# Optimization experiments

Measured on AMD Instinct MI355X. Metric: run time of the kernel, lower is better.

Reference implementation:

```python
"""Two-layer interleaved hybrid backbone for a diffusion / flow-matching generator over latent tokens.

Layer i uses token mixer (i mod 2): 0 = multi-head latent attention (low-rank compressed KV, decoupled
rotary key, 2-D axial rotary positions over the latent grid), 1 = bidirectional S5 diagonal complex
state-space layer (associative scan per direction, ZOH discretisation, GELU + GLU). Each mixer branch is
widened Mamba-style with a SiLU gate path (no separate channel mixer). Context tokens form an un-noised
prefix through the same weights, modulated by c_ctx, and read only context tokens; latent tokens read
context + latent tokens.

Inputs:  x (BATCH, SEQ, D_MODEL), c (BATCH, D_MODEL), ctx (BATCH, CTX_LEN, D_MODEL), c_ctx (D_MODEL,),
         plus per-layer parameters.
Output:  latent stream (BATCH, SEQ, D_MODEL) after a final RMSNorm.
"""
import math
import jax
import jax.numpy as jnp
from jax import lax

D_MODEL = 1024
BATCH = 8
SEQ = 2048
DEPTH = 2

GRID_W = 64
CTX_LEN = 256
N_MIXERS = 2
N_MLA_LAYERS = (DEPTH + N_MIXERS - 1) // N_MIXERS
N_S5_LAYERS = DEPTH // N_MIXERS
EPS = 1e-6

MLA_HEADS = 16
QK_NOPE_DIM = 64
QK_ROPE_DIM = 32
V_HEAD_DIM = 64
Q_LORA_RANK = 256
KV_LORA_RANK = 128
MLA_WIDTH = MLA_HEADS * V_HEAD_DIM
QK_DIM = QK_NOPE_DIM + QK_ROPE_DIM
SOFTMAX_SCALE = QK_DIM ** -0.5
ROPE_THETA = 10000.0
Q_BLOCK = 128
MLA_IN_WIDTH = Q_LORA_RANK + KV_LORA_RANK + QK_ROPE_DIM + MLA_WIDTH

S5_WIDTH = D_MODEL
S5_GROUP = 16
S5_GROUPS = S5_WIDTH // S5_GROUP
S5_STATE = 64
DT_MIN = 0.001
DT_MAX = 0.1


def rmsnorm(x, g):
    xf = x.astype(jnp.float32)
    y = xf * lax.rsqrt(jnp.mean(xf * xf, axis=-1, keepdims=True) + EPS)
    return (y * g.astype(jnp.float32)).astype(x.dtype)


def grid_positions(L):
    rows = L // GRID_W
    row = jnp.repeat(jnp.arange(rows, dtype=jnp.int32), GRID_W)
    col = jnp.tile(jnp.arange(GRID_W, dtype=jnp.int32), rows)
    return row, col


def rope_1d(x, pos):
    d = x.shape[-1]
    inv = 1.0 / (ROPE_THETA ** (jnp.arange(0, d, 2, dtype=jnp.float32) / d))
    ang = pos.astype(jnp.float32)[:, None] * inv[None, :]
    cos = jnp.cos(ang)[:, None, :].astype(x.dtype)
    sin = jnp.sin(ang)[:, None, :].astype(x.dtype)
    x1, x2 = x[..., : d // 2], x[..., d // 2:]
    return jnp.concatenate([x1 * cos - x2 * sin, x1 * sin + x2 * cos], axis=-1)


def axial_rope(x, row, col):
    h = x.shape[-1] // 2
    return jnp.concatenate([rope_1d(x[..., :h], row), rope_1d(x[..., h:], col)], axis=-1)


def mla_project(h, w_in, q_norm, w_uq, kv_norm, w_ukv):
    B_, L, _ = h.shape
    p = h @ w_in
    o1 = Q_LORA_RANK
    o2 = o1 + KV_LORA_RANK
    o3 = o2 + QK_ROPE_DIM
    cq, ckv, kr, z = p[..., :o1], p[..., o1:o2], p[..., o2:o3], p[..., o3:]
    q = (rmsnorm(cq, q_norm) @ w_uq).reshape(B_, L, MLA_HEADS, QK_DIM)
    kv = (rmsnorm(ckv, kv_norm) @ w_ukv).reshape(B_, L, MLA_HEADS, QK_NOPE_DIM + V_HEAD_DIM)
    q_nope, q_rope = q[..., :QK_NOPE_DIM], q[..., QK_NOPE_DIM:]
    k_nope, v = kv[..., :QK_NOPE_DIM], kv[..., QK_NOPE_DIM:]
    return q_nope, q_rope, k_nope, kr[:, :, None, :], v, z


def mla_keys(k_nope, kr):
    kr_b = jnp.broadcast_to(kr, k_nope.shape[:-1] + (QK_ROPE_DIM,))
    return jnp.concatenate([k_nope, kr_b], axis=-1)


def attend(q, k, v):
    s = jnp.einsum('bqhd,bkhd->bhqk', q.astype(jnp.float32), k.astype(jnp.float32)) * SOFTMAX_SCALE
    p = jax.nn.softmax(s, axis=-1)
    return jnp.einsum('bhqk,bkhd->bqhd', p, v.astype(jnp.float32)).astype(v.dtype)


def mla_mixer(h_lat, h_ctx, need_ctx, w_in, q_norm, w_uq, kv_norm, w_ukv, w_out):
    B_, L, _ = h_lat.shape
    Lc = h_ctx.shape[1]
    row, col = grid_positions(L)
    qn_l, qr_l, kn_l, kr_l, v_l, z_l = mla_project(h_lat, w_in, q_norm, w_uq, kv_norm, w_ukv)
    qn_c, qr_c, kn_c, kr_c, v_c, z_c = mla_project(h_ctx, w_in, q_norm, w_uq, kv_norm, w_ukv)
    q_lat = jnp.concatenate([qn_l, axial_rope(qr_l, row, col)], axis=-1)
    k_lat = mla_keys(kn_l, axial_rope(kr_l, row, col))
    k_ctx = mla_keys(kn_c, kr_c)
    k_all = jnp.concatenate([k_ctx, k_lat], axis=1)
    v_all = jnp.concatenate([v_c, v_l], axis=1)
    nb = L // Q_BLOCK
    qb = jnp.transpose(q_lat.reshape(B_, nb, Q_BLOCK, MLA_HEADS, QK_DIM), (1, 0, 2, 3, 4))
    ob = lax.map(lambda qq: attend(qq, k_all, v_all), qb)
    o_lat = jnp.transpose(ob, (1, 0, 2, 3, 4)).reshape(B_, L, MLA_WIDTH)
    out_lat = (o_lat * jax.nn.silu(z_l)) @ w_out
    out_ctx = None
    if need_ctx:
        q_ctx = jnp.concatenate([qn_c, qr_c], axis=-1)
        o_ctx = attend(q_ctx, k_ctx, v_c).reshape(B_, Lc, MLA_WIDTH)
        out_ctx = (o_ctx * jax.nn.silu(z_c)) @ w_out
    return out_lat, out_ctx


def s5_discretise(a_re, a_im, log_step, b_re, b_im):
    dt = jnp.exp(log_step.astype(jnp.float32))[:, None]
    ar = a_re.astype(jnp.float32)
    ai = a_im.astype(jnp.float32)
    mag = jnp.exp(ar * dt)
    lb_re = mag * jnp.cos(ai * dt)
    lb_im = mag * jnp.sin(ai * dt)
    den = ar * ar + ai * ai
    nr = lb_re - 1.0
    f_re = ((nr * ar + lb_im * ai) / den)[..., None]
    f_im = ((lb_im * ar - nr * ai) / den)[..., None]
    br = b_re.astype(jnp.float32)
    bi = b_im.astype(jnp.float32)
    bb_re = f_re * br - f_im * bi
    bb_im = f_re * bi + f_im * br
    return lb_re, lb_im, bb_re, bb_im


def linear_recurrence_combine(e1, e2):
    a1r, a1i, b1r, b1i = e1
    a2r, a2i, b2r, b2i = e2
    return (a2r * a1r - a2i * a1i,
            a2r * a1i + a2i * a1r,
            a2r * b1r - a2i * b1i + b2r,
            a2r * b1i + a2i * b1r + b2i)


def s5_scan(u, disc, c_re, c_im, s0, reverse):
    lb_re, lb_im, bb_re, bb_im = disc
    L = u.shape[1]
    bu_re = jnp.einsum('blgc,gpc->blgp', u, bb_re)
    bu_im = jnp.einsum('blgc,gpc->blgp', u, bb_im)
    if s0 is not None:
        s0r, s0i = s0
        idx = L - 1 if reverse else 0
        bu_re = bu_re.at[:, idx].add(lb_re * s0r - lb_im * s0i)
        bu_im = bu_im.at[:, idx].add(lb_re * s0i + lb_im * s0r)
    a_re = jnp.broadcast_to(lb_re, (1, L) + lb_re.shape)
    a_im = jnp.broadcast_to(lb_im, (1, L) + lb_im.shape)
    _, _, s_re, s_im = lax.associative_scan(
        linear_recurrence_combine, (a_re, a_im, bu_re, bu_im), reverse=reverse, axis=1)
    y = (jnp.einsum('blgp,gcp->blgc', s_re, c_re.astype(jnp.float32))
         - jnp.einsum('blgp,gcp->blgc', s_im, c_im.astype(jnp.float32)))
    fin = (s_re[:, 0], s_im[:, 0]) if reverse else (s_re[:, -1], s_im[:, -1])
    return y, fin


def s5_finish(y_ssm, u, z, d, w_glu, b_glu, w_out):
    B_, L, _ = u.shape
    y = y_ssm.reshape(B_, L, S5_WIDTH) + d.astype(jnp.float32) * u.astype(jnp.float32)
    y = jax.nn.gelu(y).astype(u.dtype)
    y = y * jax.nn.sigmoid(y @ w_glu + b_glu)
    return (y * jax.nn.silu(z)) @ w_out


def s5_mixer(h_lat, h_ctx, need_ctx, w_in, a_re, a_im, log_step, b_re, b_im, c_re, c_im,
             d, w_glu, b_glu, w_out):
    B_, L, _ = h_lat.shape
    Lc = h_ctx.shape[1]
    p_l = h_lat @ w_in
    p_c = h_ctx @ w_in
    u_l, z_l = p_l[..., :S5_WIDTH], p_l[..., S5_WIDTH:]
    u_c, z_c = p_c[..., :S5_WIDTH], p_c[..., S5_WIDTH:]
    g_l = u_l.astype(jnp.float32).reshape(B_, L, S5_GROUPS, S5_GROUP)
    g_c = u_c.astype(jnp.float32).reshape(B_, Lc, S5_GROUPS, S5_GROUP)
    y_l = jnp.zeros_like(g_l)
    y_c = jnp.zeros_like(g_c)
    for k, rev in enumerate((False, True)):
        disc = s5_discretise(a_re[k], a_im[k], log_step[k], b_re[k], b_im[k])
        yc_k, s_fin = s5_scan(g_c, disc, c_re[k], c_im[k], None, rev)
        yl_k, _ = s5_scan(g_l, disc, c_re[k], c_im[k], s_fin, rev)
        y_l = y_l + yl_k
        y_c = y_c + yc_k
    out_lat = s5_finish(y_l, u_l, z_l, d, w_glu, b_glu, w_out)
    out_ctx = s5_finish(y_c, u_c, z_c, d, w_glu, b_glu, w_out) if need_ctx else None
    return out_lat, out_ctx


def setup_inputs(seed: int = 0) -> dict:
    key = jax.random.key(seed)
    ks = jax.random.split(key, 32)

    def nrm(k, shape, scale):
        return jax.random.normal(k, shape, jnp.float32) * scale

    D, E = D_MODEL, MLA_WIDTH
    G, P, CH = S5_GROUPS, S5_STATE, S5_GROUP
    a_im_base = jnp.pi * jnp.arange(P, dtype=jnp.float32)
    return {
        'x': nrm(ks[0], (BATCH, SEQ, D), 1.0),
        'c': nrm(ks[1], (BATCH, D), 1.0),
        'ctx': nrm(ks[2], (BATCH, CTX_LEN, D), 1.0),
        'c_ctx': nrm(ks[3], (D,), 1.0),
        'ada_w': nrm(ks[4], (DEPTH, D, 3 * D), 0.5 * D ** -0.5),
        'ada_b': nrm(ks[5], (DEPTH, 3 * D), 0.01),
        'norm_g': 1.0 + nrm(ks[6], (DEPTH, D), 0.01),
        'mla_w_in': nrm(ks[7], (N_MLA_LAYERS, D, MLA_IN_WIDTH), D ** -0.5),
        'mla_q_norm': 1.0 + nrm(ks[8], (N_MLA_LAYERS, Q_LORA_RANK), 0.01),
        'mla_w_uq': nrm(ks[9], (N_MLA_LAYERS, Q_LORA_RANK, MLA_HEADS * QK_DIM), Q_LORA_RANK ** -0.5),
        'mla_kv_norm': 1.0 + nrm(ks[10], (N_MLA_LAYERS, KV_LORA_RANK), 0.01),
        'mla_w_ukv': nrm(ks[11], (N_MLA_LAYERS, KV_LORA_RANK, MLA_HEADS * (QK_NOPE_DIM + V_HEAD_DIM)),
                         KV_LORA_RANK ** -0.5),
        'mla_w_out': nrm(ks[12], (N_MLA_LAYERS, E, D), E ** -0.5),
        's5_w_in': nrm(ks[13], (N_S5_LAYERS, D, 2 * S5_WIDTH), D ** -0.5),
        's5_a_re': -0.5 + nrm(ks[14], (N_S5_LAYERS, 2, G, P), 0.01),
        's5_a_im': a_im_base + nrm(ks[15], (N_S5_LAYERS, 2, G, P), 0.01),
        's5_log_step': jax.random.uniform(ks[16], (N_S5_LAYERS, 2, G), jnp.float32,
                                          math.log(DT_MIN), math.log(DT_MAX)),
        's5_b_re': nrm(ks[17], (N_S5_LAYERS, 2, G, P, CH), (2 * CH) ** -0.5),
        's5_b_im': nrm(ks[18], (N_S5_LAYERS, 2, G, P, CH), (2 * CH) ** -0.5),
        's5_c_re': nrm(ks[19], (N_S5_LAYERS, 2, G, CH, P), P ** -0.5),
        's5_c_im': nrm(ks[20], (N_S5_LAYERS, 2, G, CH, P), P ** -0.5),
        's5_d': nrm(ks[21], (N_S5_LAYERS, S5_WIDTH), 1.0),
        's5_w_glu': nrm(ks[22], (N_S5_LAYERS, S5_WIDTH, S5_WIDTH), S5_WIDTH ** -0.5),
        's5_b_glu': nrm(ks[23], (N_S5_LAYERS, S5_WIDTH), 0.01),
        's5_w_out': nrm(ks[24], (N_S5_LAYERS, S5_WIDTH, D), S5_WIDTH ** -0.5),
        'final_g': 1.0 + nrm(ks[25], (D,), 0.01),
    }


def reference(x, c, ctx, c_ctx, ada_w, ada_b, norm_g,
              mla_w_in, mla_q_norm, mla_w_uq, mla_kv_norm, mla_w_ukv, mla_w_out,
              s5_w_in, s5_a_re, s5_a_im, s5_log_step, s5_b_re, s5_b_im, s5_c_re, s5_c_im,
              s5_d, s5_w_glu, s5_b_glu, s5_w_out, final_g):
    silu_c = jax.nn.silu(c)
    silu_cc = jax.nn.silu(c_ctx)
    for i in range(DEPTH):
        need_ctx = i < DEPTH - 1
        mod_l = silu_c @ ada_w[i] + ada_b[i]
        mod_c = silu_cc @ ada_w[i] + ada_b[i]
        sh_l, sc_l, gt_l = jnp.split(mod_l, 3, axis=-1)
        sh_c, sc_c, gt_c = jnp.split(mod_c, 3, axis=-1)
        h_l = rmsnorm(x, norm_g[i]) * (1.0 + sc_l[:, None, :]) + sh_l[:, None, :]
        h_c = rmsnorm(ctx, norm_g[i]) * (1.0 + sc_c) + sh_c
        j = i // N_MIXERS
        if i % N_MIXERS == 0:
            o_l, o_c = mla_mixer(h_l, h_c, need_ctx, mla_w_in[j], mla_q_norm[j], mla_w_uq[j],
                                 mla_kv_norm[j], mla_w_ukv[j], mla_w_out[j])
        else:
            o_l, o_c = s5_mixer(h_l, h_c, need_ctx, s5_w_in[j], s5_a_re[j], s5_a_im[j],
                                s5_log_step[j], s5_b_re[j], s5_b_im[j], s5_c_re[j], s5_c_im[j],
                                s5_d[j], s5_w_glu[j], s5_b_glu[j], s5_w_out[j])
        x = x + gt_l[:, None, :] * o_l
        if need_ctx:
            ctx = ctx + gt_c * o_c
    return rmsnorm(x, final_g)
```

## Files before the change

kernel.hip:

```cpp
#include <hip/hip_runtime.h>
#include <hip/hip_cooperative_groups.h>
#include <cstdio>
namespace cg = cooperative_groups;
#ifndef DUP
#define DUP 0
#endif
#ifndef USE_NAIVE
#define USE_NAIVE 0
#endif
#ifndef SINGLE_LAUNCH
#define SINGLE_LAUNCH 1
#endif

#define DI __device__ __forceinline__
typedef unsigned short bfr;

constexpr int D = 1024, NB = 8, SEQ = 2048, LC = 256, LALL = 2304;
constexpr int TOK = NB * LALL;
constexpr int NLAT = NB * SEQ;
constexpr int NH = 16, DQK = 96, DV = 64;
constexpr int NIN0 = 1440, NIN1 = 2048;
constexpr float EPS = 1e-6f;
constexpr float QSCALE = 0.10206207261596577f * 1.4426950408889634f;
constexpr int TC = 32;
constexpr int NCH = LALL / TC;
constexpr int NCHL = SEQ / TC;

enum { I_X = 0, I_C, I_CTX, I_CCTX, I_ADAW, I_ADAB, I_NORMG, I_WIN0, I_QNORM, I_WUQ, I_KVNORM, I_WUKV, I_WOUT0,
       I_WIN1, I_ARE, I_AIM, I_LOGSTEP, I_BRE, I_BIM, I_CRE, I_CIM, I_S5D, I_WGLU, I_BGLU, I_WOUT1, I_FINALG, N_INPUTS };

constexpr size_t al256(size_t x) { return (x + 255) & ~(size_t)255; }
constexpr size_t O_WT_IN0 = 0;
constexpr size_t O_WT_UQ = O_WT_IN0 + al256((size_t)NIN0 * 1024 * 2);
constexpr size_t O_WT_UKV = O_WT_UQ + al256((size_t)1536 * 256 * 2);
constexpr size_t O_WT_OUT0 = O_WT_UKV + al256((size_t)2048 * 128 * 2);
constexpr size_t O_WT_IN1 = O_WT_OUT0 + al256((size_t)1024 * 1024 * 2);
constexpr size_t O_WT_GLU = O_WT_IN1 + al256((size_t)2048 * 1024 * 2);
constexpr size_t O_WT_OUT1 = O_WT_GLU + al256((size_t)1024 * 1024 * 2);
constexpr size_t O_MOD = O_WT_OUT1 + al256((size_t)1024 * 1024 * 2);
constexpr size_t O_RS0 = O_MOD + al256((size_t)2 * 9 * 3072 * 4);
constexpr size_t O_PART1 = O_RS0 + al256((size_t)TOK * 4);
constexpr size_t O_PART2 = O_PART1 + al256((size_t)16 * TOK * 4);
constexpr size_t O_X1CTX = O_PART2 + al256((size_t)16 * NLAT * 4);
constexpr size_t O_KTAB = O_X1CTX + al256((size_t)NB * LC * 1024 * 4);
constexpr size_t O_WST = O_KTAB + al256((size_t)64 * 63 * 256 * 2);
constexpr size_t O_VOP = O_WST + al256((size_t)64 * 256 * 512 * 2);
constexpr size_t O_BAR = O_VOP + al256((size_t)64 * 512 * 256 * 2);
constexpr size_t BAR_BYTES = 3456 * 4;
constexpr size_t O_LAYER = O_BAR + al256(BAR_BYTES);
constexpr size_t O_PC = O_LAYER;
constexpr size_t O_SZ0 = O_PC + al256((size_t)TOK * 384 * 2);
constexpr size_t O_K = O_SZ0 + al256((size_t)TOK * 1024 * 2);
constexpr size_t O_VT = O_K + al256((size_t)NB * NH * LALL * 64 * 2);
constexpr size_t O_OG = O_VT + al256((size_t)NB * NH * DV * LALL * 2);
constexpr size_t O_KR = O_OG + al256((size_t)TOK * 1024 * 2);
constexpr size_t O_END0 = O_KR + al256((size_t)TOK * 32 * 2);
constexpr size_t O_U2 = O_LAYER;
constexpr size_t O_SZ1 = O_U2 + al256((size_t)64 * TOK * 16 * 2);
constexpr size_t O_SLOC = O_SZ1 + al256((size_t)NLAT * 1024 * 2);
constexpr size_t O_SIN = O_SLOC + al256((size_t)64 * (NB * NCH) * 256 * 4);
constexpr size_t O_YG = O_SIN + al256((size_t)64 * (NB * NCHL) * 256 * 2);
constexpr size_t O_END1 = O_YG + al256((size_t)NLAT * 1024 * 2);
constexpr size_t O_Y2 = O_SLOC;
constexpr size_t WS_NEED = (O_END0 > O_END1 ? O_END0 : O_END1);
static_assert(WS_NEED <= (size_t)256 * 1024 * 1024, "workspace too large");
static_assert((size_t)NB * NH * LALL * DQK * 2 <= (size_t)NLAT * 1024 * 4, "Q does not fit d_out");

struct Params {
  const float* in[N_INPUTS];
  float* out;
  char* ws;
  int prog[32];
  int nprog;
  int pad;
};

DI bfr f2bf(float x) {
  unsigned u = __float_as_uint(x);
  u += 0x7fffu + ((u >> 16) & 1u);
  return (bfr)(u >> 16);
}
typedef __bf16 bf2_t __attribute__((ext_vector_type(2)));
typedef float f2_t __attribute__((ext_vector_type(2)));
DI unsigned pk2(float a, float b) {
  f2_t v = {a, b};
  bf2_t r = __builtin_convertvector(v, bf2_t);
  return __builtin_bit_cast(unsigned, r);
}
DI int opaque_tid() {
  int t = threadIdx.x;
  asm volatile("" : "+v"(t));
  return t;
}
DI float bf2f(bfr b) { return __uint_as_float(((unsigned)b) << 16); }
DI float silu_f(float v) { return v / (1.f + __expf(-v)); }
DI float sigmoid_f(float v) { return 1.f / (1.f + __expf(-v)); }
DI float gelu_tanh(float v) {
  float u = 0.7978845608028654f * (v + 0.044715f * v * v * v);
  return 0.5f * v * (1.f + tanhf(u));
}
DI float wave_sum(float v) {
#pragma unroll
  for (int o = 32; o > 0; o >>= 1) v += __shfl_xor(v, o);
  return v;
}
DI float wave_max(float v) {
#pragma unroll
  for (int o = 32; o > 0; o >>= 1) v = fmaxf(v, __shfl_xor(v, o));
  return v;
}
DI const float* xrow0(const Params& p, int tok) {
  int b = tok / LALL, pos = tok - b * LALL;
  return pos < LC ? p.in[I_CTX] + ((size_t)(b * LC + pos)) * D : p.in[I_X] + ((size_t)(b * SEQ + pos - LC)) * D;
}
DI float* xrow1(const Params& p, int tok) {
  int b = tok / LALL, pos = tok - b * LALL;
  return pos < LC ? (float*)(p.ws + O_X1CTX) + ((size_t)(b * LC + pos)) * D : p.out + ((size_t)(b * SEQ + pos - LC)) * D;
}
DI const float* modrow(const Params& p, int layer, int tok) {
  int b = tok / LALL, pos = tok - b * LALL;
  int r = pos < LC ? 8 : b;
  return (const float*)(p.ws + O_MOD) + ((size_t)(layer * 9 + r)) * 3072;
}
DI void rope_cs(int fi, int posv, float& cs, float& sn) {
  float inv = __builtin_amdgcn_exp2f(-(float)fi * (13.287712379549449f / 8.f));
  float rev = (float)posv * inv * 0.15915494309189535f;
  rev -= floorf(rev);
  sn = __builtin_amdgcn_sinf(rev);
  cs = __builtin_amdgcn_cosf(rev);
}
DI float rope_apply(int j, float v, float vp, int lpos) {
  int posv = (j & 16) ? (lpos & 63) : (lpos >> 6);
  float cs, sn;
  rope_cs(j & 7, posv, cs, sn);
  return (j & 8) ? (vp * sn + v * cs) : (v * cs - vp * sn);
}

DI void s5_disc(const Params& p, int dir, int g, int pp, double& dt, double& ar, double& ai, float& fr, float& fi) {
  dt = exp((double)p.in[I_LOGSTEP][dir * 64 + g]);
  ar = (double)p.in[I_ARE][(dir * 64 + g) * 64 + pp];
  ai = (double)p.in[I_AIM][(dir * 64 + g) * 64 + pp];
  double mag = exp(ar * dt);
  double a = ai * dt;
  a -= 6.283185307179586 * rint(a * 0.15915494309189535);
  float sn, cs;
  sincosf((float)a, &sn, &cs);
  double lr = mag * (double)cs, li = mag * (double)sn;
  double den = ar * ar + ai * ai, nr = lr - 1.0;
  fr = (float)((nr * ar + li * ai) / den);
  fi = (float)((li * ar - nr * ai) / den);
}
DI void s5_pow(double dt, double ar, double ai, int k, float& wr, float& wi) {
  double mag = exp(ar * dt * (double)k);
  double a = ai * dt * (double)k;
  a -= 6.283185307179586 * rint(a * 0.15915494309189535);
  float sn, cs;
  sincosf((float)a, &sn, &cs);
  wr = (float)mag * cs;
  wi = (float)mag * sn;
}

enum { PH_PREP = 0, PH_N1, PH_N2, PH_N3, PH_N4, PH_N4B, PH_N5, PH_N6A, PH_N6B, PH_N9, PH_N10, PH_N10B, PH_FINAL,
       PH_O1, PH_O2, PH_O3, PH_O4, PH_O5, PH_O6, PH_O7, PH_O8, PH_O9, PH_O10, PH_COUNT };

constexpr int SMEM_BYTES = 48 * 1024;


DI void prep_transpose(const Params& p, int widx, int tile, char* smem) {
  const int tidx_ = opaque_tid();
  int K, N;
  size_t dst;
  const float* W;
  const float* scl = nullptr;
  switch (widx) {
    case 0: W = p.in[I_WIN0]; K = 1024; N = NIN0; dst = O_WT_IN0; break;
    case 1: W = p.in[I_WUQ]; K = 256; N = 1536; dst = O_WT_UQ; scl = p.in[I_QNORM]; break;
    case 2: W = p.in[I_WUKV]; K = 128; N = 2048; dst = O_WT_UKV; scl = p.in[I_KVNORM]; break;
    case 3: W = p.in[I_WOUT0]; K = 1024; N = 1024; dst = O_WT_OUT0; break;
    case 4: W = p.in[I_WIN1]; K = 1024; N = NIN1; dst = O_WT_IN1; break;
    case 5: W = p.in[I_WGLU]; K = 1024; N = 1024; dst = O_WT_GLU; break;
    default: W = p.in[I_WOUT1]; K = 1024; N = 1024; dst = O_WT_OUT1; break;
  }
  float (*t)[33] = (float (*)[33])smem;
  int ntn = N / 32;
  int kt = tile / ntn, nt = tile - kt * ntn;
  int tx = tidx_ & 31, ty = tidx_ >> 5;
  float v[16];
#pragma unroll
  for (int i = 0; i < 16; ++i) {
    int k = kt * 128 + ty + 8 * i, n = nt * 32 + tx;
    v[i] = W[(size_t)k * N + n];
  }
  if (scl) {
#pragma unroll
    for (int i = 0; i < 16; ++i) v[i] *= scl[kt * 128 + ty + 8 * i];
  }
#pragma unroll
  for (int i = 0; i < 16; ++i) t[ty + 8 * i][tx] = v[i];
  __syncthreads();
  bfr* Wt = (bfr*)(p.ws + dst);
  {
    int nl = tidx_ >> 3, kc = (tidx_ & 7) * 16;
    unsigned w[8];
#pragma unroll
    for (int j = 0; j < 8; ++j) w[j] = pk2(t[kc + 2 * j][nl], t[kc + 2 * j + 1][nl]);
    uint4* dstp = (uint4*)(Wt + (size_t)(nt * 32 + nl) * K + kt * 128 + kc);
    dstp[0] = make_uint4(w[0], w[1], w[2], w[3]);
    dstp[1] = make_uint4(w[4], w[5], w[6], w[7]);
  }
  __syncthreads();
}

DI void prep_mod(const Params& p, int unit, char* smem) {
  const int tidx_ = opaque_tid();
  int layer = unit / 192, cgp = unit - layer * 192;
  float* sil = (float*)smem;
  float* red = sil + 9 * 1024;
  for (int i = tidx_; i < 9 * 1024; i += 256) {
    int r = i >> 10, k = i & 1023;
    float v = r < 8 ? p.in[I_C][r * 1024 + k] : p.in[I_CCTX][k];
    sil[i] = silu_f(v);
  }
  __syncthreads();
  int nn = tidx_ & 15, kg = tidx_ >> 4;
  int n = cgp * 16 + nn;
  const float* W = p.in[I_ADAW] + (size_t)layer * 1024 * 3072 + n;
  float acc[9];
#pragma unroll
  for (int r = 0; r < 9; ++r) acc[r] = 0.f;
#pragma unroll 8
  for (int k = kg * 64; k < kg * 64 + 64; ++k) {
    float w = W[(size_t)k * 3072];
#pragma unroll
    for (int r = 0; r < 9; ++r) acc[r] += sil[r * 1024 + k] * w;
  }
#pragma unroll
  for (int r = 0; r < 9; ++r) red[(kg * 9 + r) * 16 + nn] = acc[r];
  __syncthreads();
  if (tidx_ < 144) {
    int r = tidx_ >> 4, c = tidx_ & 15;
    int nc = cgp * 16 + c;
    float s = p.in[I_ADAB][layer * 3072 + nc];
#pragma unroll
    for (int g = 0; g < 16; ++g) s += red[(g * 9 + r) * 16 + c];
    ((float*)(p.ws + O_MOD))[((size_t)(layer * 9 + r)) * 3072 + nc] = s;
  }
  __syncthreads();
}

DI void prep_rs0(const Params& p, int unit) {
  const int tidx_ = opaque_tid();
  int tok = unit * 4 + (tidx_ >> 6);
  int lane = tidx_ & 63;
  const float4* r = (const float4*)xrow0(p, tok);
  float s = 0.f;
#pragma unroll
  for (int i = 0; i < 4; ++i) {
    float4 v = r[lane + 64 * i];
    s += v.x * v.x + v.y * v.y + v.z * v.z + v.w * v.w;
  }
  s = wave_sum(s);
  if (lane == 0) ((float*)(p.ws + O_RS0))[tok] = rsqrtf(s * (1.f / 1024.f) + EPS);
}

DI void prep_ktab(const Params& p, int unit, char* smem) {
  const int tidx_ = opaque_tid();
  int g = unit / 7, lg = unit - g * 7;
  float2* E = (float2*)smem;
  int tid = tidx_;
  for (int i = tid; i < 9 * 128; i += 256) {
    int l = i >> 7, dir = (i >> 6) & 1, pp = i & 63;
    int lag = lg * 9 + l - 31;
    bool used = (dir == 0) ? (lag >= 0) : (lag <= 0);
    float2 e = make_float2(0.f, 0.f);
    if (used) {
      double dt, ar, ai;
      float fr, fi, wr, wi;
      s5_disc(p, dir, g, pp, dt, ar, ai, fr, fi);
      s5_pow(dt, ar, ai, lag < 0 ? -lag : lag, wr, wi);
      e.x = wr * fr - wi * fi;
      e.y = wr * fi + wi * fr;
    }
    E[i] = e;
  }
  __syncthreads();
  int c = tid >> 4, c2 = tid & 15;
  float acc[9];
#pragma unroll
  for (int l = 0; l < 9; ++l) acc[l] = 0.f;
  for (int dir = 0; dir < 2; ++dir) {
    const float* bre = p.in[I_BRE] + ((size_t)(dir * 64 + g)) * 64 * 16;
    const float* bim = p.in[I_BIM] + ((size_t)(dir * 64 + g)) * 64 * 16;
    const float* cre = p.in[I_CRE] + ((size_t)(dir * 64 + g)) * 16 * 64;
    const float* cim = p.in[I_CIM] + ((size_t)(dir * 64 + g)) * 16 * 64;
#pragma unroll 4
    for (int pp = 0; pp < 64; ++pp) {
      float br = bre[pp * 16 + c2], bi = bim[pp * 16 + c2];
      float cr = cre[c * 64 + pp], ci = cim[c * 64 + pp];
      float mr = cr * br - ci * bi, mi = cr * bi + ci * br;
#pragma unroll
      for (int l = 0; l < 9; ++l) {
        float2 e = E[(l * 2 + dir) * 64 + pp];
        acc[l] += mr * e.x - mi * e.y;
      }
    }
  }
  bfr* KT = (bfr*)(p.ws + O_KTAB);
#pragma unroll
  for (int l = 0; l < 9; ++l) KT[(((size_t)g * 63 + lg * 9 + l) * 16 + c) * 16 + c2] = f2bf(acc[l]);
  __syncthreads();
}

DI void prep_ops(const Params& p, int unit) {
  const int tidx_ = opaque_tid();
  int idx = unit * 256 + tidx_;
  int pp = idx & 63, t = (idx >> 6) & 31, dir = (idx >> 11) & 1, g = idx >> 12;
  double dt, ar, ai;
  float fr, fi, wr, wi;
  s5_disc(p, dir, g, pp, dt, ar, ai, fr, fi);
  s5_pow(dt, ar, ai, dir == 0 ? (TC - 1 - t) : t, wr, wi);
  float er = wr * fr - wi * fi, ei = wr * fi + wi * fr;
  const float* bre = p.in[I_BRE] + (((size_t)(dir * 64 + g)) * 64 + pp) * 16;
  const float* bim = p.in[I_BIM] + (((size_t)(dir * 64 + g)) * 64 + pp) * 16;
  bfr* wst = (bfr*)(p.ws + O_WST) + (size_t)g * 256 * 512;
  bfr* rre = wst + (size_t)(dir * 128 + pp) * 512 + t * 16;
  bfr* rim = wst + (size_t)(dir * 128 + 64 + pp) * 512 + t * 16;
#pragma unroll
  for (int c2 = 0; c2 < 16; ++c2) {
    float br = bre[c2], bi = bim[c2];
    rre[c2] = f2bf(er * br - ei * bi);
    rim[c2] = f2bf(er * bi + ei * br);
  }
  s5_pow(dt, ar, ai, dir == 0 ? (t + 1) : (TC - t), wr, wi);
  const float* cre = p.in[I_CRE] + ((size_t)(dir * 64 + g)) * 16 * 64;
  const float* cim = p.in[I_CIM] + ((size_t)(dir * 64 + g)) * 16 * 64;
  bfr* vop = (bfr*)(p.ws + O_VOP) + (size_t)g * 512 * 256;
#pragma unroll
  for (int c = 0; c < 16; ++c) {
    float cr = cre[c * 64 + pp], ci = cim[c * 64 + pp];
    float dr = cr * wr - ci * wi, di = cr * wi + ci * wr;
    vop[(size_t)(t * 16 + c) * 256 + dir * 128 + pp] = f2bf(dr);
    vop[(size_t)(t * 16 + c) * 256 + dir * 128 + 64 + pp] = f2bf(-di);
  }
}

constexpr int TR_T0 = 8 * 45, TR_T1 = 2 * 48, TR_T2 = 1 * 64, TR_T3 = 256, TR_T4 = 8 * 64, TR_T5 = 256, TR_T6 = 256;
constexpr int TR_TOTAL = TR_T0 + TR_T1 + TR_T2 + TR_T3 + TR_T4 + TR_T5 + TR_T6;
constexpr int U_MOD = 384, U_RS0 = TOK / 4, U_KTAB = 64 * 7, U_OPS = 64 * 2 * 64 * 32 / 256;
constexpr int PREP_UNITS = TR_TOTAL + U_MOD + U_RS0 + U_KTAB + U_OPS;

DI void phase_prep(const Params& p, char* smem) {
  for (int u = blockIdx.x; u < PREP_UNITS; u += gridDim.x) {
    int v = u;
    if (v < U_MOD) { prep_mod(p, v, smem); continue; }
    v -= U_MOD;
    if (v < TR_TOTAL) {
      int w = 0;
      if (v >= TR_T0) { v -= TR_T0; w = 1;
        if (v >= TR_T1) { v -= TR_T1; w = 2;
          if (v >= TR_T2) { v -= TR_T2; w = 3;
            if (v >= TR_T3) { v -= TR_T3; w = 4;
              if (v >= TR_T4) { v -= TR_T4; w = 5;
                if (v >= TR_T5) { v -= TR_T5; w = 6; } } } } } }
      prep_transpose(p, w, v, smem);
      continue;
    }
    v -= TR_TOTAL;
    if (v < U_RS0) { prep_rs0(p, v); continue; }
    v -= U_RS0;
    if (v < U_KTAB) { prep_ktab(p, v, smem); continue; }
    v -= U_KTAB;
    prep_ops(p, v);
  }
}

DI void phase_n1(const Params& p) {
  const float* W = p.in[I_WIN0];
  const float* rs0 = (const float*)(p.ws + O_RS0);
  const float* ng = p.in[I_NORMG];
  const size_t total = (size_t)TOK * NIN0;
  for (size_t idx = (size_t)blockIdx.x * 256 + threadIdx.x; idx < total; idx += (size_t)gridDim.x * 256) {
    int tok = (int)(idx / NIN0), n = (int)(idx - (size_t)tok * NIN0);
    int b = tok / LALL, pos = tok - b * LALL;
    bool lat = pos >= LC;
    const float* xr = xrow0(p, tok);
    const float* md = modrow(p, 0, tok);
    float rs = rs0[tok];
    bool rope = lat && n >= 384 && n < 416;
    int n2 = rope ? (n ^ 8) : n;
    float acc = 0.f, acc2 = 0.f;
    for (int k = 0; k < 1024; ++k) {
      float h = xr[k] * rs * ng[k] * (1.f + md[1024 + k]) + md[k];
      acc += h * W[(size_t)k * NIN0 + n];
      acc2 += h * W[(size_t)k * NIN0 + n2];
    }
    if (n < 384) {
      ((bfr*)(p.ws + O_PC))[(size_t)tok * 384 + n] = f2bf(acc);
    } else if (n < 416) {
      int j = n - 384;
      float v = rope ? rope_apply(j, acc, acc2, pos - LC) : acc;
      bfr bv = f2bf(v);
      bfr* K = (bfr*)(p.ws + O_K);
      for (int h = 0; h < NH; ++h) K[(((size_t)(b * NH + h)) * LALL + pos) * DQK + 64 + j] = bv;
    } else {
      ((bfr*)(p.ws + O_SZ0))[(size_t)tok * 1024 + (n - 416)] = f2bf(silu_f(acc));
    }
  }
}

DI void phase_n2(const Params& p) {
  const int NTOT = 1536 + 2048;
  const bfr* PC = (const bfr*)(p.ws + O_PC);
  const size_t total = (size_t)TOK * NTOT;
  bfr* Q = (bfr*)p.out;
  bfr* K = (bfr*)(p.ws + O_K);
  bfr* VT = (bfr*)(p.ws + O_VT);
  for (size_t idx = (size_t)blockIdx.x * 256 + threadIdx.x; idx < total; idx += (size_t)gridDim.x * 256) {
    int tok = (int)(idx / NTOT), n = (int)(idx - (size_t)tok * NTOT);
    int b = tok / LALL, pos = tok - b * LALL;
    bool lat = pos >= LC;
    if (n < 1536) {
      int h = n / 96, d = n - h * 96;
      bool rope = lat && d >= 64;
      int n2 = rope ? (n ^ 8) : n;
      const float* W = p.in[I_WUQ];
      const float* qn = p.in[I_QNORM];
      float acc = 0.f, acc2 = 0.f, ss = 0.f;
      for (int k = 0; k < 256; ++k) {
        float a = bf2f(PC[(size_t)tok * 384 + k]);
        ss += a * a;
        float aw = a * qn[k];
        acc += aw * W[(size_t)k * 1536 + n];
        acc2 += aw * W[(size_t)k * 1536 + n2];
      }
      float r = rsqrtf(ss * (1.f / 256.f) + EPS);
      acc *= r; acc2 *= r;
      float v = rope ? rope_apply(d - 64, acc, acc2, pos - LC) : acc;
      Q[(((size_t)(b * NH + h)) * LALL + pos) * DQK + d] = f2bf(v * QSCALE);
    } else {
      int n3 = n - 1536;
      int h = n3 / 128, d = n3 - h * 128;
      const float* W = p.in[I_WUKV];
      const float* kn = p.in[I_KVNORM];
      float acc = 0.f, ss = 0.f;
      for (int k = 0; k < 128; ++k) {
        float a = bf2f(PC[(size_t)tok * 384 + 256 + k]);
        ss += a * a;
        acc += a * kn[k] * W[(size_t)k * 2048 + n3];
      }
      acc *= rsqrtf(ss * (1.f / 128.f) + EPS);
      if (d < 64) K[(((size_t)(b * NH + h)) * LALL + pos) * DQK + d] = f2bf(acc);
      else VT[(((size_t)(b * NH + h)) * DV + (d - 64)) * LALL + pos] = f2bf(acc);
    }
  }
}

DI void phase_n3(const Params& p) {
  const bfr* Q = (const bfr*)p.out;
  const bfr* K = (const bfr*)(p.ws + O_K);
  const bfr* VT = (const bfr*)(p.ws + O_VT);
  const bfr* SZ = (const bfr*)(p.ws + O_SZ0);
  bfr* OG = (bfr*)(p.ws + O_OG);
  int lane = threadIdx.x & 63;
  const int total = NB * NH * LALL;
  for (int w = blockIdx.x * 4 + (threadIdx.x >> 6); w < total; w += gridDim.x * 4) {
    int bh = w / LALL, pos = w - bh * LALL;
    int b = bh / NH, h = bh - b * NH;
    int nk = pos < LC ? LC : LALL;
    const bfr* q = Q + ((size_t)bh * LALL + pos) * DQK;
    const bfr* kb = K + (size_t)bh * LALL * DQK;
    const bfr* vb = VT + (size_t)bh * DV * LALL;
    float s[36];
    float mx = -1e30f;
#pragma unroll
    for (int i = 0; i < 36; ++i) {
      int key = i * 64 + lane;
      float a = -1e30f;
      if (key < nk) {
        a = 0.f;
        const bfr* kr = kb + (size_t)key * DQK;
        for (int d = 0; d < DQK; ++d) a += bf2f(q[d]) * bf2f(kr[d]);
      }
      s[i] = a;
      mx = fmaxf(mx, a);
    }
    mx = wave_max(mx);
    float l = 0.f;
    float o[64];
#pragma unroll
    for (int d = 0; d < 64; ++d) o[d] = 0.f;
#pragma unroll
    for (int i = 0; i < 36; ++i) {
      int key = i * 64 + lane;
      if (key < nk) {
        float pr = exp2f(s[i] - mx);
        l += pr;
#pragma unroll
        for (int d = 0; d < 64; ++d) o[d] += pr * bf2f(vb[(size_t)d * LALL + key]);
      }
    }
    l = wave_sum(l);
    float mine = 0.f;
#pragma unroll
    for (int d = 0; d < 64; ++d) {
      float t = wave_sum(o[d]);
      if (lane == d) mine = t;
    }
    int tok = b * LALL + pos;
    float z = bf2f(SZ[(size_t)tok * 1024 + h * 64 + lane]);
    OG[(size_t)tok * 1024 + h * 64 + lane] = f2bf(mine / l * z);
  }
}

DI void phase_n4(const Params& p) {
  const float* W = p.in[I_WOUT0];
  const bfr* OG = (const bfr*)(p.ws + O_OG);
  const size_t total = (size_t)TOK * 1024;
  for (size_t idx = (size_t)blockIdx.x * 256 + threadIdx.x; idx < total; idx += (size_t)gridDim.x * 256) {
    int tok = (int)(idx >> 10), n = (int)(idx & 1023);
    float acc = 0.f;
    for (int k = 0; k < 1024; ++k) acc += bf2f(OG[(size_t)tok * 1024 + k]) * W[(size_t)k * 1024 + n];
    float v = xrow0(p, tok)[n] + modrow(p, 0, tok)[2048 + n] * acc;
    xrow1(p, tok)[n] = v;
  }
}

DI void phase_rowsq(const Params& p, int layer) {
  int lane = threadIdx.x & 63;
  int nrows = layer == 1 ? TOK : NLAT;
  float* part = (float*)(p.ws + (layer == 1 ? O_PART1 : O_PART2));
  for (int r = blockIdx.x * 4 + (threadIdx.x >> 6); r < nrows; r += gridDim.x * 4) {
    const float4* row = (const float4*)(layer == 1 ? xrow1(p, r) : p.out + (size_t)r * D);
    float s = 0.f;
#pragma unroll
    for (int i = 0; i < 4; ++i) {
      float4 v = row[lane + 64 * i];
      s += v.x * v.x + v.y * v.y + v.z * v.z + v.w * v.w;
    }
    s = wave_sum(s);
    if (lane < 16) part[(size_t)lane * nrows + r] = lane == 0 ? s : 0.f;
  }
}
DI float rs_from_part(const float* part, int nrows, int r) {
  float s = 0.f;
#pragma unroll
  for (int j = 0; j < 16; ++j) s += part[(size_t)j * nrows + r];
  return rsqrtf(s * (1.f / 1024.f) + EPS);
}

DI void phase_n5(const Params& p) {
  const float* W = p.in[I_WIN1];
  const float* ng = p.in[I_NORMG] + 1024;
  const float* part = (const float*)(p.ws + O_PART1);
  bfr* U2 = (bfr*)(p.ws + O_U2);
  bfr* SZ1 = (bfr*)(p.ws + O_SZ1);
  const size_t total = (size_t)TOK * NIN1;
  for (size_t idx = (size_t)blockIdx.x * 256 + threadIdx.x; idx < total; idx += (size_t)gridDim.x * 256) {
    int tok = (int)(idx >> 11), n = (int)(idx & 2047);
    int b = tok / LALL, pos = tok - b * LALL;
    bool lat = pos >= LC;
    if (!lat && n >= 1024) continue;
    const float* xr = xrow1(p, tok);
    const float* md = modrow(p, 1, tok);
    float rs = rs_from_part(part, TOK, tok);
    float acc = 0.f;
    for (int k = 0; k < 1024; ++k) {
      float h = xr[k] * rs * ng[k] * (1.f + md[1024 + k]) + md[k];
      acc += h * W[(size_t)k * NIN1 + n];
    }
    if (n < 1024) U2[((size_t)(n >> 4) * TOK + tok) * 16 + (n & 15)] = f2bf(acc);
    else SZ1[((size_t)(b * SEQ + pos - LC)) * 1024 + (n - 1024)] = f2bf(silu_f(acc));
  }
}

DI void phase_n6(const Params& p, int dir) {
  int lane = threadIdx.x & 63;
  const bfr* U2 = (const bfr*)(p.ws + O_U2);
  bfr* YF = (bfr*)(p.ws + O_Y2);
  bfr* YG = (bfr*)(p.ws + O_YG);
  for (int w = blockIdx.x * 4 + (threadIdx.x >> 6); w < NB * 64; w += gridDim.x * 4) {
    int b = w >> 6, g = w & 63;
    double dt, ar, ai;
    float fr, fi, lr, li;
    s5_disc(p, dir, g, lane, dt, ar, ai, fr, fi);
    s5_pow(dt, ar, ai, 1, lr, li);
    float bbr[16], bbi[16], ccr[16], cci[16];
    const float* bre = p.in[I_BRE] + (((size_t)(dir * 64 + g)) * 64 + lane) * 16;
    const float* bim = p.in[I_BIM] + (((size_t)(dir * 64 + g)) * 64 + lane) * 16;
    const float* cre = p.in[I_CRE] + ((size_t)(dir * 64 + g)) * 16 * 64;
    const float* cim = p.in[I_CIM] + ((size_t)(dir * 64 + g)) * 16 * 64;
#pragma unroll
    for (int c = 0; c < 16; ++c) {
      float br = bre[c], bi = bim[c];
      bbr[c] = fr * br - fi * bi;
      bbi[c] = fr * bi + fi * br;
      ccr[c] = cre[c * 64 + lane];
      cci[c] = cim[c * 64 + lane];
    }
    float sr = 0.f, si = 0.f;
    const bfr* ub = U2 + ((size_t)g * TOK + (size_t)b * LALL) * 16;
    for (int step = 0; step < LALL; ++step) {
      int pos = dir == 0 ? step : (step < LC ? (LC - 1 - step) : (LALL - 1 - (step - LC)));
      const bfr* ur = ub + (size_t)pos * 16;
      float ur_f[16];
      float br = 0.f, bi = 0.f;
#pragma unroll
      for (int c = 0; c < 16; ++c) {
        float uv = bf2f(ur[c]);
        ur_f[c] = uv;
        br += bbr[c] * uv;
        bi += bbi[c] * uv;
      }
      float nr = lr * sr - li * si + br;
      float ni = lr * si + li * sr + bi;
      sr = nr; si = ni;
      if (pos >= LC) {
        float mine = 0.f, myu = 0.f;
#pragma unroll
        for (int c = 0; c < 16; ++c) {
          float t = wave_sum(ccr[c] * sr - cci[c] * si);
          if (lane == c) { mine = t; myu = ur_f[c]; }
        }
        if (lane < 16) {
          size_t o = ((size_t)(b * SEQ + pos - LC)) * 1024 + g * 16 + lane;
          if (dir == 0) YF[o] = f2bf(mine);
          else {
            float y = bf2f(YF[o]) + mine + p.in[I_S5D][g * 16 + lane] * myu;
            YG[o] = f2bf(gelu_tanh(y));
          }
        }
      }
    }
  }
}

DI void phase_n9(const Params& p) {
  const float* W = p.in[I_WGLU];
  const bfr* YG = (const bfr*)(p.ws + O_YG);
  const bfr* SZ1 = (const bfr*)(p.ws + O_SZ1);
  bfr* Y2 = (bfr*)(p.ws + O_Y2);
  const size_t total = (size_t)NLAT * 1024;
  for (size_t idx = (size_t)blockIdx.x * 256 + threadIdx.x; idx < total; idx += (size_t)gridDim.x * 256) {
    int lt = (int)(idx >> 10), n = (int)(idx & 1023);
    float acc = p.in[I_BGLU][n];
    for (int k = 0; k < 1024; ++k) acc += bf2f(YG[(size_t)lt * 1024 + k]) * W[(size_t)k * 1024 + n];
    float y = bf2f(YG[idx]);
    Y2[idx] = f2bf(y * sigmoid_f(acc) * bf2f(SZ1[idx]));
  }
}

DI void phase_n10(const Params& p) {
  const float* W = p.in[I_WOUT1];
  const bfr* Y2 = (const bfr*)(p.ws + O_Y2);
  const float* mod = (const float*)(p.ws + O_MOD);
  const size_t total = (size_t)NLAT * 1024;
  for (size_t idx = (size_t)blockIdx.x * 256 + threadIdx.x; idx < total; idx += (size_t)gridDim.x * 256) {
    int lt = (int)(idx >> 10), n = (int)(idx & 1023);
    int b = lt >> 11;
    float acc = 0.f;
    for (int k = 0; k < 1024; ++k) acc += bf2f(Y2[(size_t)lt * 1024 + k]) * W[(size_t)k * 1024 + n];
    p.out[idx] = p.out[idx] + mod[((size_t)(9 + b)) * 3072 + 2048 + n] * acc;
  }
}

DI void phase_final(const Params& p) {
  const int tidx_ = opaque_tid();
  const float* part = (const float*)(p.ws + O_PART2);
  const float* fg = p.in[I_FINALG];
  int lane = tidx_ & 63;
  for (int r = blockIdx.x * 4 + (tidx_ >> 6); r < NLAT; r += gridDim.x * 4) {
    float rs = rs_from_part(part, NLAT, r);
    float4* row = (float4*)(p.out + (size_t)r * D);
    const float4* g4 = (const float4*)fg;
#pragma unroll
    for (int i = 0; i < 4; ++i) {
      float4 v = row[lane + 64 * i];
      float4 g = g4[lane + 64 * i];
      v.x *= rs * g.x; v.y *= rs * g.y; v.z *= rs * g.z; v.w *= rs * g.w;
      row[lane + 64 * i] = v;
    }
  }
}

typedef short bf16x8 __attribute__((ext_vector_type(8)));
typedef short s16x4 __attribute__((ext_vector_type(4)));
typedef float f32x16 __attribute__((ext_vector_type(16)));
#define SCHED_FENCE() __builtin_amdgcn_sched_barrier(0)
#define MFMA32(a, b, c) __builtin_amdgcn_mfma_f32_32x32x16_bf16((a), (b), (c), 0, 0, 0)
DI int xcd_swz(int u, int per) {
  int x = u & 7, q = u >> 3;
  int qq = q / per;
  return (x + 8 * qq) * per + (q - qq * per);
}
DI int crow(int i, int h) { return (i & 3) + 8 * (i >> 2) + 4 * h; }

constexpr int LDT = 72;
struct GemmSmem {
  bfr A[128 * LDT];
  bfr B[128 * LDT];
  float gs[1024];
  float sh[1024];
  float rs[128];
};
static_assert(sizeof(GemmSmem) <= SMEM_BYTES, "smem");

DI void zero_acc(f32x16 (&acc)[2][2]) {
#pragma unroll
  for (int a = 0; a < 2; ++a)
#pragma unroll
    for (int b = 0; b < 2; ++b)
#pragma unroll
      for (int i = 0; i < 16; ++i) acc[a][b][i] = 0.f;
}

template <bool AF32, class AAddr, class BAddr>
DI void gemm_main(f32x16 (&acc)[2][2], int KT, AAddr aaddr, BAddr baddr, GemmSmem* sm) {
  const int tid = opaque_tid(), lane = tid & 63, wave = tid >> 6;
  const int wm = wave >> 1, wn = wave & 1, r = lane & 31, h = lane >> 5;
  uint4 bv0, bv1, bv2, bv3, av0, av1, av2, av3;
  float4 af0, af1, af2, af3, af4, af5, af6, af7;
  const int lrow = tid >> 3, lkc = (tid & 7) * 8;
  const int frow = tid >> 4, fkc = (tid & 15) * 4;
#define GM_LOAD(KT_)                                                                     \
  {                                                                                      \
    const int kk_ = (KT_) * 64;                                                          \
    bv0 = *(const uint4*)baddr(lrow, kk_ + lkc);                                         \
    bv1 = *(const uint4*)baddr(lrow + 32, kk_ + lkc);                                    \
    bv2 = *(const uint4*)baddr(lrow + 64, kk_ + lkc);                                    \
    bv3 = *(const uint4*)baddr(lrow + 96, kk_ + lkc);                                    \
    if constexpr (AF32) {                                                                \
      af0 = *(const float4*)(aaddr(frow) + kk_ + fkc);                                   \
      af1 = *(const float4*)(aaddr(frow + 16) + kk_ + fkc);                              \
      af2 = *(const float4*)(aaddr(frow + 32) + kk_ + fkc);                              \
      af3 = *(const float4*)(aaddr(frow + 48) + kk_ + fkc);                              \
      af4 = *(const float4*)(aaddr(frow + 64) + kk_ + fkc);                              \
      af5 = *(const float4*)(aaddr(frow + 80) + kk_ + fkc);                              \
      af6 = *(const float4*)(aaddr(frow + 96) + kk_ + fkc);                              \
      af7 = *(const float4*)(aaddr(frow + 112) + kk_ + fkc);                             \
    } else {                                                                             \
      av0 = *(const uint4*)aaddr(lrow, kk_ + lkc);                                       \
      av1 = *(const uint4*)aaddr(lrow + 32, kk_ + lkc);                                  \
      av2 = *(const uint4*)aaddr(lrow + 64, kk_ + lkc);                                  \
      av3 = *(const uint4*)aaddr(lrow + 96, kk_ + lkc);                                  \
    }                                                                                    \
  }
#define GM_STF(AF_, ROW_)                                                                \
  {                                                                                      \
    float rr_ = sm->rs[ROW_];                                                            \
    uint2 o_;                                                                            \
    o_.x = pk2(AF_.x * rr_ * g_.x + s_.x, AF_.y * rr_ * g_.y + s_.y);                    \
    o_.y = pk2(AF_.z * rr_ * g_.z + s_.z, AF_.w * rr_ * g_.w + s_.w);                    \
    *(uint2*)(sm->A + (ROW_) * LDT + fkc) = o_;                                          \
  }
#define GM_STORE(KT_)                                                                    \
  {                                                                                      \
    *(uint4*)(sm->B + lrow * LDT + lkc) = bv0;                                           \
    *(uint4*)(sm->B + (lrow + 32) * LDT + lkc) = bv1;                                    \
    *(uint4*)(sm->B + (lrow + 64) * LDT + lkc) = bv2;                                    \
    *(uint4*)(sm->B + (lrow + 96) * LDT + lkc) = bv3;                                    \
    if constexpr (AF32) {                                                                \
      const int k_ = (KT_) * 64 + fkc;                                                   \
      const float4 g_ = *(const float4*)(sm->gs + k_);                                   \
      const float4 s_ = *(const float4*)(sm->sh + k_);                                   \
      GM_STF(af0, frow) GM_STF(af1, frow + 16) GM_STF(af2, frow + 32) GM_STF(af3, frow + 48) \
      GM_STF(af4, frow + 64) GM_STF(af5, frow + 80) GM_STF(af6, frow + 96) GM_STF(af7, frow + 112) \
    } else {                                                                             \
      *(uint4*)(sm->A + lrow * LDT + lkc) = av0;                                         \
      *(uint4*)(sm->A + (lrow + 32) * LDT + lkc) = av1;                                  \
      *(uint4*)(sm->A + (lrow + 64) * LDT + lkc) = av2;                                  \
      *(uint4*)(sm->A + (lrow + 96) * LDT + lkc) = av3;                                  \
    }                                                                                    \
  }
#define GM_COMPUTE()                                                                                           \
  _Pragma("unroll") for (int ks = 0; ks < 4; ++ks) {                                                           \
    bf16x8 a_[2], b_[2];                                                                                       \
    _Pragma("unroll") for (int mi = 0; mi < 2; ++mi)                                                           \
        a_[mi] = *(const bf16x8*)(sm->A + (wm * 64 + mi * 32 + r) * LDT + ks * 16 + h * 8);                    \
    _Pragma("unroll") for (int ni = 0; ni < 2; ++ni)                                                           \
        b_[ni] = *(const bf16x8*)(sm->B + (wn * 64 + ni * 32 + r) * LDT + ks * 16 + h * 8);                    \
    _Pragma("unroll") for (int mi = 0; mi < 2; ++mi)                                                           \
        _Pragma("unroll") for (int ni = 0; ni < 2; ++ni) acc[mi][ni] = MFMA32(a_[mi], b_[ni], acc[mi][ni]);    \
  }
  if constexpr (AF32) {
    GM_LOAD(0)
    for (int kt = 0; kt < KT; ++kt) {
      GM_STORE(kt)
      __syncthreads();
      if (kt + 1 < KT) GM_LOAD(kt + 1)
      SCHED_FENCE();
      GM_COMPUTE()
      __syncthreads();
    }
  } else {
    uint4 cv0, cv1, cv2, cv3, dv0, dv1, dv2, dv3;
#define GM_LOAD16(KT_, A0, A1, A2, A3, B0, B1, B2, B3)     \
  {                                                        \
    const int kk_ = (KT_) * 64 + lkc;                      \
    B0 = *(const uint4*)baddr(lrow, kk_);                  \
    B1 = *(const uint4*)baddr(lrow + 32, kk_);             \
    B2 = *(const uint4*)baddr(lrow + 64, kk_);             \
    B3 = *(const uint4*)baddr(lrow + 96, kk_);             \
    A0 = *(const uint4*)aaddr(lrow, kk_);                  \
    A1 = *(const uint4*)aaddr(lrow + 32, kk_);             \
    A2 = *(const uint4*)aaddr(lrow + 64, kk_);             \
    A3 = *(const uint4*)aaddr(lrow + 96, kk_);             \
  }
#define GM_STORE16(A0, A1, A2, A3, B0, B1, B2, B3)         \
  {                                                        \
    *(uint4*)(sm->B + lrow * LDT + lkc) = B0;              \
    *(uint4*)(sm->B + (lrow + 32) * LDT + lkc) = B1;       \
    *(uint4*)(sm->B + (lrow + 64) * LDT + lkc) = B2;       \
    *(uint4*)(sm->B + (lrow + 96) * LDT + lkc) = B3;       \
    *(uint4*)(sm->A + lrow * LDT + lkc) = A0;              \
    *(uint4*)(sm->A + (lrow + 32) * LDT + lkc) = A1;       \
    *(uint4*)(sm->A + (lrow + 64) * LDT + lkc) = A2;       \
    *(uint4*)(sm->A + (lrow + 96) * LDT + lkc) = A3;       \
  }
    GM_LOAD16(0, av0, av1, av2, av3, bv0, bv1, bv2, bv3)
    GM_LOAD16(1, cv0, cv1, cv2, cv3, dv0, dv1, dv2, dv3)
    SCHED_FENCE();
    for (int kt = 0; kt < KT; kt += 2) {
      GM_STORE16(av0, av1, av2, av3, bv0, bv1, bv2, bv3)
      __syncthreads();
      if (kt + 2 < KT) GM_LOAD16(kt + 2, av0, av1, av2, av3, bv0, bv1, bv2, bv3)
      SCHED_FENCE();
      GM_COMPUTE()
      __syncthreads();
      GM_STORE16(cv0, cv1, cv2, cv3, dv0, dv1, dv2, dv3)
      __syncthreads();
      if (kt + 3 < KT) GM_LOAD16(kt + 3, cv0, cv1, cv2, cv3, dv0, dv1, dv2, dv3)
      SCHED_FENCE();
      GM_COMPUTE()
      __syncthreads();
    }
  }
}

DI float transpose_reduce16(float (&v)[16], int lane) {
  float r8[8], r4[4], r2[2];
  {
    bool up = lane & 8;
#pragma unroll
    for (int i = 0; i < 8; ++i) {
      float send = up ? v[i] : v[i + 8];
      float keep = up ? v[i + 8] : v[i];
      r8[i] = keep + __shfl_xor(send, 8);
    }
  }
  {
    bool up = lane & 4;
#pragma unroll
    for (int i = 0; i < 4; ++i) {
      float send = up ? r8[i] : r8[i + 4];
      float keep = up ? r8[i + 4] : r8[i];
      r4[i] = keep + __shfl_xor(send, 4);
    }
  }
  {
    bool up = lane & 2;
#pragma unroll
    for (int i = 0; i < 2; ++i) {
      float send = up ? r4[i] : r4[i + 2];
      float keep = up ? r4[i + 2] : r4[i];
      r2[i] = keep + __shfl_xor(send, 2);
    }
  }
  bool up = lane & 1;
  float send = up ? r2[0] : r2[1];
  float keep = up ? r2[1] : r2[0];
  return keep + __shfl_xor(send, 1);
}

#define WAVE_IDS                                              \
  const int tid = opaque_tid(), lane = tid & 63, wave = tid >> 6; \
  const int wm = wave >> 1, wn = wave & 1, r = lane & 31, h = lane >> 5; \
  (void)wm; (void)wn; (void)r; (void)h;

DI void phase_o1(const Params& p, char* smem) {
  GemmSmem* sm = (GemmSmem*)smem;
  WAVE_IDS
  const int NT = 12, units = (TOK / 128) * NT;
  const bfr* WT = (const bfr*)(p.ws + O_WT_IN0);
  const float* RS0 = (const float*)(p.ws + O_RS0);
  bfr* PC = (bfr*)(p.ws + O_PC);
  bfr* SZ0 = (bfr*)(p.ws + O_SZ0);
  bfr* KRb = (bfr*)(p.ws + O_KR);
  for (int u = blockIdx.x; u < units; u += gridDim.x) {
    const int us = xcd_swz(u, NT);
    int mt = us / NT, nt = us - mt * NT;
    int m0 = mt * 128, n0 = nt * 128;
    __syncthreads();
    const float* md = modrow(p, 0, m0);
    const float* ng = p.in[I_NORMG];
    for (int k = tid; k < 1024; k += 256) {
      sm->gs[k] = ng[k] * (1.f + md[1024 + k]);
      sm->sh[k] = md[k];
    }
    if (tid < 128) sm->rs[tid] = RS0[m0 + tid];
    __syncthreads();
    const float* abase = xrow0(p, m0);
    f32x16 acc[2][2];
    zero_acc(acc);
    gemm_main<true>(
        acc, 16, [&](int row) { return abase + (size_t)row * 1024; },
        [&](int row, int k) {
          int n = n0 + row;
          n = n < NIN0 ? n : NIN0 - 1;
          return WT + (size_t)n * 1024 + k;
        },
        sm);
    int b = m0 / LALL, pos0 = m0 - b * LALL;
    bool lat = pos0 >= LC;
#pragma unroll
    for (int mi = 0; mi < 2; ++mi)
#pragma unroll
      for (int ni = 0; ni < 2; ++ni) {
        int col0 = n0 + wn * 64 + ni * 32;
        if (col0 >= NIN0) continue;
        int col = col0 + r;
#pragma unroll
        for (int i = 0; i < 16; ++i) {
          int row = wm * 64 + mi * 32 + crow(i, h);
          int tok = m0 + row;
          float v = acc[mi][ni][i];
          if (col0 < 384) {
            PC[(size_t)tok * 384 + col] = f2bf(v);
          } else if (col0 == 384) {
            float vp = __shfl_xor(v, 8);
            int pos = pos0 + row;
            float val = lat ? rope_apply(r, v, vp, pos - LC) : v;
            KRb[(size_t)tok * 32 + r] = f2bf(val);
          } else {
            SZ0[(size_t)tok * 1024 + (col - 416)] = f2bf(silu_f(v));
          }
          SCHED_FENCE();
        }
      }
  }
}

DI void phase_o2(const Params& p, char* smem) {
  GemmSmem* sm = (GemmSmem*)smem;
  WAVE_IDS
  const int UQ = (TOK / 128) * 12, UKV = (TOK / 128) * 16;
  const bfr* PC = (const bfr*)(p.ws + O_PC);
  bfr* Q = (bfr*)p.out;
  bfr* Kb = (bfr*)(p.ws + O_K);
  bfr* VT = (bfr*)(p.ws + O_VT);
  for (int u = blockIdx.x; u < UQ + UKV; u += gridDim.x) {
    const int us = xcd_swz(u, 28);
    int mt = us / 28, rem = us - mt * 28;
    bool isq = rem < 12;
    int nt = isq ? rem : rem - 12;
    int m0 = mt * 128, n0 = nt * 128;
    int Kd = isq ? 256 : 128;
    int aoff = isq ? 0 : 256;
    const bfr* WT = (const bfr*)(p.ws + (isq ? O_WT_UQ : O_WT_UKV));
    __syncthreads();
    {
      int row = tid >> 1, half = tid & 1;
      const bfr* ap = PC + (size_t)(m0 + row) * 384 + aoff + half * (Kd / 2);
      float ss = 0.f;
      for (int j = 0; j < Kd / 16; ++j) {
        uint4 v = *(const uint4*)(ap + j * 8);
        unsigned w[4] = {v.x, v.y, v.z, v.w};
#pragma unroll
        for (int e = 0; e < 4; ++e) {
          float lo = __uint_as_float(w[e] << 16), hi = __uint_as_float(w[e] & 0xffff0000u);
          ss += lo * lo + hi * hi;
        }
      }
      ss += __shfl_xor(ss, 1);
      if (half == 0) sm->rs[row] = rsqrtf(ss / (float)Kd + EPS);
    }
    __syncthreads();
    f32x16 acc[2][2];
    zero_acc(acc);
    gemm_main<false>(
        acc, Kd / 64, [&](int row, int k) { return PC + (size_t)(m0 + row) * 384 + aoff + k; },
        [&](int row, int k) { return WT + (size_t)(n0 + row) * Kd + k; }, sm);
    int b = m0 / LALL, pos0 = m0 - b * LALL;
    bool lat = pos0 >= LC;
#pragma unroll
    for (int mi = 0; mi < 2; ++mi)
#pragma unroll
      for (int ni = 0; ni < 2; ++ni) {
        int col0 = n0 + wn * 64 + ni * 32;
        if (isq) {
          int hh = col0 / 96, d0 = col0 - hh * 96;
          bool rope = lat && d0 == 64;
#pragma unroll
          for (int i = 0; i < 16; ++i) {
            int row = wm * 64 + mi * 32 + crow(i, h);
            int pos = pos0 + row;
            float v = acc[mi][ni][i] * sm->rs[row];
            float vp = __shfl_xor(v, 8);
            float val = rope ? rope_apply(r, v, vp, pos - LC) : v;
            Q[(((size_t)(b * NH + hh)) * LALL + pos) * DQK + d0 + r] = f2bf(val * QSCALE);
            SCHED_FENCE();
          }
        } else {
          int hh = col0 >> 7, d0 = col0 & 127;
          if (d0 < 64) {
#pragma unroll
            for (int i = 0; i < 16; ++i) {
              int row = wm * 64 + mi * 32 + crow(i, h);
              int pos = pos0 + row;
              float v = acc[mi][ni][i] * sm->rs[row];
              Kb[(((size_t)(b * NH + hh)) * LALL + pos) * 64 + d0 + r] = f2bf(v);
              SCHED_FENCE();
            }
          } else {
            int dvv = d0 - 64 + r;
#pragma unroll
            for (int g4 = 0; g4 < 4; ++g4) {
              int row = wm * 64 + mi * 32 + 8 * g4 + 4 * h;
              int pos = pos0 + row;
              uint2 o;
              o.x = pk2(acc[mi][ni][4 * g4 + 0] * sm->rs[row + 0], acc[mi][ni][4 * g4 + 1] * sm->rs[row + 1]);
              o.y = pk2(acc[mi][ni][4 * g4 + 2] * sm->rs[row + 2], acc[mi][ni][4 * g4 + 3] * sm->rs[row + 3]);
              *(uint2*)(VT + (((size_t)(b * NH + hh)) * DV + dvv) * LALL + pos) = o;
            }
          }
        }
      }
  }
}

constexpr int KLD = 104;
constexpr int VLD = 68;
struct AttnSmem {
  bfr K[64 * KLD];
  bfr V[64 * VLD];
};
static_assert(sizeof(AttnSmem) <= SMEM_BYTES, "smem");

DI void attn_item(const Params& p, AttnSmem* sm, int bh, int qpos0, int nkeys) {
  WAVE_IDS
  const bfr* Q = (const bfr*)p.out;
  const bfr* Kg = (const bfr*)(p.ws + O_K) + (size_t)bh * LALL * 64;
  const bfr* KRg = (const bfr*)(p.ws + O_KR) + (size_t)(bh / NH) * LALL * 32;
  const bfr* Vg = (const bfr*)(p.ws + O_VT) + (size_t)bh * DV * LALL;
  const int qpos = qpos0 + wave * 32 + r;
  bf16x8 bq[6];
  {
    const bfr* qp = Q + ((size_t)bh * LALL + qpos) * DQK + 8 * h;
#pragma unroll
    for (int s = 0; s < 6; ++s) bq[s] = *(const bf16x8*)(qp + 16 * s);
  }
  f32x16 o[2];
#pragma unroll
  for (int d = 0; d < 2; ++d)
#pragma unroll
    for (int i = 0; i < 16; ++i) o[d][i] = 0.f;
  float mrun = 0.f, lrun = 0.f;
  uint4 kv0, kv1, kv2, vv0, vv1;
  const int kr0 = tid / 12, kc0 = (tid - kr0 * 12) * 8;
  const int kr1 = (tid + 256) / 12, kc1 = (tid + 256 - kr1 * 12) * 8;
  const int kr2 = (tid + 512) / 12, kc2 = (tid + 512 - kr2 * 12) * 8;
  const int vr0 = tid >> 3, vc0 = (tid & 7) * 8;
  const bfr* kp0 = kc0 < 64 ? Kg + (size_t)kr0 * 64 + kc0 : KRg + (size_t)kr0 * 32 + (kc0 - 64);
  const bfr* kp1 = kc1 < 64 ? Kg + (size_t)kr1 * 64 + kc1 : KRg + (size_t)kr1 * 32 + (kc1 - 64);
  const bfr* kp2 = kc2 < 64 ? Kg + (size_t)kr2 * 64 + kc2 : KRg + (size_t)kr2 * 32 + (kc2 - 64);
  const int ks0 = kc0 < 64 ? 64 : 32, ks1 = kc1 < 64 ? 64 : 32, ks2 = kc2 < 64 ? 64 : 32;
#define AT_GLOAD(KEY0_)                                                          \
  {                                                                              \
    const int key0_ = (KEY0_);                                                   \
    kv0 = *(const uint4*)(kp0 + (size_t)key0_ * ks0);                            \
    kv1 = *(const uint4*)(kp1 + (size_t)key0_ * ks1);                            \
    kv2 = *(const uint4*)(kp2 + (size_t)key0_ * ks2);                            \
    vv0 = *(const uint4*)(Vg + (size_t)vr0 * LALL + key0_ + vc0);                \
    vv1 = *(const uint4*)(Vg + (size_t)(vr0 + 32) * LALL + key0_ + vc0);         \
  }
#define AT_LSTORE()                                                              \
  {                                                                              \
    *(uint4*)(sm->K + kr0 * KLD + kc0) = kv0;                                    \
    *(uint4*)(sm->K + kr1 * KLD + kc1) = kv1;                                    \
    *(uint4*)(sm->K + kr2 * KLD + kc2) = kv2;                                    \
    uint2* d0_ = (uint2*)(sm->V + vr0 * VLD + vc0);                              \
    d0_[0] = make_uint2(vv0.x, vv0.y);                                           \
    d0_[1] = make_uint2(vv0.z, vv0.w);                                           \
    uint2* d1_ = (uint2*)(sm->V + (vr0 + 32) * VLD + vc0);                       \
    d1_[0] = make_uint2(vv1.x, vv1.y);                                           \
    d1_[1] = make_uint2(vv1.z, vv1.w);                                           \
  }
  const int NTI = nkeys / 64;
  AT_GLOAD(0)
  for (int it = 0; it < NTI; ++it) {
    AT_LSTORE()
    __syncthreads();
    if (it + 1 < NTI) AT_GLOAD((it + 1) * 64)
    SCHED_FENCE();
    f32x16 st[2];
    const float ninit = -mrun;
#pragma unroll
    for (int kb = 0; kb < 2; ++kb)
#pragma unroll
      for (int i = 0; i < 16; ++i) st[kb][i] = ninit;
#pragma unroll
    for (int s = 0; s < 6; ++s) {
#pragma unroll
      for (int kb = 0; kb < 2; ++kb) {
        bf16x8 ka = *(const bf16x8*)(sm->K + (kb * 32 + r) * KLD + 16 * s + 8 * h);
        st[kb] = MFMA32(ka, bq[s], st[kb]);
      }
    }
    float mx = fmaxf(fmaxf(st[0][0], st[0][1]), st[1][0]);
#pragma unroll
    for (int i = 2; i < 16; i += 2) mx = fmaxf(fmaxf(mx, st[0][i]), st[0][i + 1]);
#pragma unroll
    for (int i = 1; i < 15; i += 2) mx = fmaxf(fmaxf(mx, st[1][i]), st[1][i + 1]);
    mx = fmaxf(mx, st[1][15]);
    mx = fmaxf(mx, __shfl_xor(mx, 32));
    const bool need = (it == 0) || (mx > 8.f);
    if (__any(need)) {
      const float delta = need ? mx : 0.f;
      const float alpha = __builtin_amdgcn_exp2f(-delta);
      mrun += delta;
      lrun *= alpha;
#pragma unroll
      for (int d = 0; d < 2; ++d)
#pragma unroll
        for (int i = 0; i < 16; ++i) o[d][i] *= alpha;
#pragma unroll
      for (int kb = 0; kb < 2; ++kb)
#pragma unroll
        for (int i = 0; i < 16; ++i) st[kb][i] -= delta;
    }
    float ps = 0.f;
#pragma unroll
    for (int kb = 0; kb < 2; ++kb)
#pragma unroll
      for (int i = 0; i < 16; ++i) {
        float e = __builtin_amdgcn_exp2f(st[kb][i]);
        st[kb][i] = e;
        ps += e;
      }
    lrun += ps;
#pragma unroll
    for (int kb = 0; kb < 2; ++kb)
#pragma unroll
      for (int s2 = 0; s2 < 2; ++s2) {
        unsigned pw[4];
#pragma unroll
        for (int j = 0; j < 4; ++j) pw[j] = pk2(st[kb][8 * s2 + 2 * j], st[kb][8 * s2 + 2 * j + 1]);
        bf16x8 pb;
        {
          uint4 t = make_uint4(pw[0], pw[1], pw[2], pw[3]);
          pb = __builtin_bit_cast(bf16x8, t);
        }
#pragma unroll
        for (int d = 0; d < 2; ++d) {
          const bfr* vp = sm->V + (d * 32 + r) * VLD + kb * 32 + 16 * s2 + 4 * h;
          uint2 lo = *(const uint2*)vp;
          uint2 hi = *(const uint2*)(vp + 8);
          uint4 t = make_uint4(lo.x, lo.y, hi.x, hi.y);
          bf16x8 va = __builtin_bit_cast(bf16x8, t);
          o[d] = MFMA32(va, pb, o[d]);
        }
      }
    __syncthreads();
  }
  float ltot = lrun + __shfl_xor(lrun, 32);
  float inv = 1.f / ltot;
  int b = bh / NH, hh = bh - b * NH;
  size_t tok = (size_t)b * LALL + qpos;
  const bfr* SZ = (const bfr*)(p.ws + O_SZ0) + tok * 1024 + hh * 64;
  bfr* OG = (bfr*)(p.ws + O_OG) + tok * 1024 + hh * 64;
#pragma unroll
  for (int d = 0; d < 2; ++d)
#pragma unroll
    for (int g4 = 0; g4 < 4; ++g4) {
      int dv0 = d * 32 + 8 * g4 + 4 * h;
      uint2 z = *(const uint2*)(SZ + dv0);
      float z0 = __uint_as_float(z.x << 16), z1 = __uint_as_float(z.x & 0xffff0000u);
      float z2 = __uint_as_float(z.y << 16), z3 = __uint_as_float(z.y & 0xffff0000u);
      uint2 ov;
      ov.x = pk2(o[d][4 * g4 + 0] * inv * z0, o[d][4 * g4 + 1] * inv * z1);
      ov.y = pk2(o[d][4 * g4 + 2] * inv * z2, o[d][4 * g4 + 3] * inv * z3);
      *(uint2*)(OG + dv0) = ov;
    }
}

DI void phase_o3(const Params& p, char* smem) {
  AttnSmem* sm = (AttnSmem*)smem;
  const int xcd = blockIdx.x & 7, local = blockIdx.x >> 3, nloc = gridDim.x >> 3;
  for (int j = local; j < 256; j += nloc) {
    int u = xcd * 256 + j;
    attn_item(p, sm, u >> 4, LC + (u & 15) * 128, LALL);
  }
  for (int j = local; j < 32; j += nloc) {
    int u = xcd * 32 + j;
    attn_item(p, sm, u >> 1, (u & 1) * 128, LC);
  }
}

template <int LAYER>
DI void phase_oproj(const Params& p, char* smem) {
  GemmSmem* sm = (GemmSmem*)smem;
  WAVE_IDS
  constexpr int NROWS = LAYER == 0 ? TOK : NLAT;
  const int NT = 8, units = (NROWS / 128) * NT;
  const bfr* Ab = (const bfr*)(p.ws + (LAYER == 0 ? O_OG : O_Y2));
  const bfr* WT = (const bfr*)(p.ws + (LAYER == 0 ? O_WT_OUT0 : O_WT_OUT1));
  float* part = (float*)(p.ws + (LAYER == 0 ? O_PART1 : O_PART2));
  for (int u = blockIdx.x; u < units; u += gridDim.x) {
    const int us = xcd_swz(u, NT);
    int mt = us / NT, nt = us - mt * NT;
    int m0 = mt * 128, n0 = nt * 128;
    f32x16 acc[2][2];
    zero_acc(acc);
    gemm_main<false>(
        acc, 16, [&](int row, int k) { return Ab + (size_t)(m0 + row) * 1024 + k; },
        [&](int row, int k) { return WT + (size_t)(n0 + row) * 1024 + k; }, sm);
    const float* xin;
    float* xout;
    const float* gt;
    if (LAYER == 0) {
      xin = xrow0(p, m0);
      xout = xrow1(p, m0);
      gt = modrow(p, 0, m0) + 2048;
    } else {
      xin = p.out + (size_t)m0 * 1024;
      xout = p.out + (size_t)m0 * 1024;
      gt = (const float*)(p.ws + O_MOD) + ((size_t)(9 + (m0 >> 11))) * 3072 + 2048;
    }
    float tot = 0.f;
#pragma unroll
    for (int mi = 0; mi < 2; ++mi) {
      float sq[16];
#pragma unroll
      for (int i = 0; i < 16; ++i) sq[i] = 0.f;
#pragma unroll
      for (int ni = 0; ni < 2; ++ni) {
        int col = n0 + wn * 64 + ni * 32 + r;
        float g = gt[col];
        float xv[16];
#pragma unroll
        for (int i = 0; i < 16; ++i) xv[i] = xin[(size_t)(wm * 64 + mi * 32 + crow(i, h)) * 1024 + col];
        SCHED_FENCE();
#pragma unroll
        for (int i = 0; i < 16; ++i) {
          int row = wm * 64 + mi * 32 + crow(i, h);
          float v = xv[i] + g * acc[mi][ni][i];
          xout[(size_t)row * 1024 + col] = v;
          sq[i] += v * v;
        }
        SCHED_FENCE();
      }
      float t = transpose_reduce16(sq, lane);
      t += __shfl_xor(t, 16);
      if (((lane >> 4) & 1) == mi) tot = t;
    }
    int idx = lane & 31;
    int row = m0 + wm * 64 + (idx >> 4) * 32 + crow(idx & 15, h);
    part[(size_t)(nt * 2 + wn) * NROWS + row] = tot;
  }
}

DI void phase_o5(const Params& p, char* smem) {
  GemmSmem* sm = (GemmSmem*)smem;
  WAVE_IDS
  const int NT = 16, units = (TOK / 128) * NT;
  const bfr* WT = (const bfr*)(p.ws + O_WT_IN1);
  const float* part = (const float*)(p.ws + O_PART1);
  bfr* U2 = (bfr*)(p.ws + O_U2);
  bfr* SZ1 = (bfr*)(p.ws + O_SZ1);
  for (int u = blockIdx.x; u < units; u += gridDim.x) {
    const int us = xcd_swz(u, NT);
    int mt = us / NT, nt = us - mt * NT;
    int m0 = mt * 128, n0 = nt * 128;
    int b = m0 / LALL, pos0 = m0 - b * LALL;
    bool lat = pos0 >= LC;
    if (!lat && nt >= 8) continue;
    __syncthreads();
    const float* md = modrow(p, 1, m0);
    const float* ng = p.in[I_NORMG] + 1024;
    for (int k = tid; k < 1024; k += 256) {
      sm->gs[k] = ng[k] * (1.f + md[1024 + k]);
      sm->sh[k] = md[k];
    }
    if (tid < 128) sm->rs[tid] = rs_from_part(part, TOK, m0 + tid);
    __syncthreads();
    const float* abase = xrow1(p, m0);
    f32x16 acc[2][2];
    zero_acc(acc);
    gemm_main<true>(
        acc, 16, [&](int row) { return abase + (size_t)row * 1024; },
        [&](int row, int k) { return WT + (size_t)(n0 + row) * 1024 + k; }, sm);
#pragma unroll
    for (int mi = 0; mi < 2; ++mi)
#pragma unroll
      for (int ni = 0; ni < 2; ++ni) {
        int col = n0 + wn * 64 + ni * 32 + r;
#pragma unroll
        for (int i = 0; i < 16; ++i) {
          int row = wm * 64 + mi * 32 + crow(i, h);
          int tok = m0 + row;
          float v = acc[mi][ni][i];
          if (col < 1024) U2[((size_t)(col >> 4) * TOK + tok) * 16 + (col & 15)] = f2bf(v);
          else SZ1[((size_t)(b * SEQ + pos0 + row - LC)) * 1024 + (col - 1024)] = f2bf(silu_f(v));
          SCHED_FENCE();
        }
      }
  }
}

DI void phase_o6(const Params& p, char* smem) {
  GemmSmem* sm = (GemmSmem*)smem;
  WAVE_IDS
  const int NROW = NB * NCH;
  const int units = 64 * 5 * 2;
  const bfr* U2 = (const bfr*)(p.ws + O_U2);
  const bfr* WST = (const bfr*)(p.ws + O_WST);
  float* SLOC = (float*)(p.ws + O_SLOC);
  for (int u = blockIdx.x; u < units; u += gridDim.x) {
    const int us = xcd_swz(u, 10);
    int g = us / 10, rem = us - g * 10;
    int mt = rem >> 1, nt = rem & 1;
    int m0 = mt * 128, n0 = nt * 128;
    const bfr* Ag = U2 + (size_t)g * TOK * 16;
    const bfr* Bg = WST + (size_t)g * 256 * 512;
    f32x16 acc[2][2];
    zero_acc(acc);
    gemm_main<false>(
        acc, 8,
        [&](int row, int k) {
          int rr = m0 + row;
          rr = rr < NROW ? rr : NROW - 1;
          return Ag + (size_t)rr * 512 + k;
        },
        [&](int row, int k) { return Bg + (size_t)(n0 + row) * 512 + k; }, sm);
#pragma unroll
    for (int mi = 0; mi < 2; ++mi)
#pragma unroll
      for (int ni = 0; ni < 2; ++ni) {
        int col = n0 + wn * 64 + ni * 32 + r;
#pragma unroll
        for (int i = 0; i < 16; ++i) {
          int row = m0 + wm * 64 + mi * 32 + crow(i, h);
          if (row < NROW) SLOC[((size_t)g * NROW + row) * 256 + col] = acc[mi][ni][i];
        }
      }
  }
}

DI void phase_o7(const Params& p) {
  const int tidx_ = opaque_tid();
  const float* SLOC = (const float*)(p.ws + O_SLOC);
  bfr* SIN = (bfr*)(p.ws + O_SIN);
  const int total = NB * 64 * 2 * 64;
  for (int idx = blockIdx.x * 256 + tidx_; idx < total; idx += gridDim.x * 256) {
    int pp = idx & 63, dir = (idx >> 6) & 1, g = (idx >> 7) & 63, b = idx >> 13;
    double dt, ar, ai;
    float fr, fi, lr, li;
    s5_disc(p, dir, g, pp, dt, ar, ai, fr, fi);
    s5_pow(dt, ar, ai, TC, lr, li);
    float sr = 0.f, si = 0.f;
#pragma unroll 8
    for (int step = 0; step < NCH; ++step) {
      int cp = dir == 0 ? step : (step < 8 ? 7 - step : NCH - 1 - (step - 8));
      const float* sl = SLOC + ((size_t)g * (NB * NCH) + b * NCH + cp) * 256 + dir * 128 + pp;
#ifdef PROBE_NOCARRY
      if ((dir == 0 && cp == 8) || (dir == 1 && cp == NCH - 1)) { sr = 0.f; si = 0.f; }
#endif
      if (cp >= 8) {
        bfr* so = SIN + ((size_t)g * (NB * NCHL) + b * NCHL + (cp - 8)) * 256 + dir * 128 + pp;
        so[0] = f2bf(sr);
        so[64] = f2bf(si);
      }
      float lre = sl[0], lim = sl[64];
      float nr = lr * sr - li * si + lre;
      float ni = lr * si + li * sr + lim;
      sr = nr;
      si = ni;
    }
  }
}

DI void phase_o8(const Params& p, char* smem) {
  GemmSmem* sm = (GemmSmem*)smem;
  WAVE_IDS
  const int units = 64 * 4 * 4;
  const bfr* U2 = (const bfr*)(p.ws + O_U2);
  const bfr* SIN = (const bfr*)(p.ws + O_SIN);
  const bfr* KTAB = (const bfr*)(p.ws + O_KTAB);
  const bfr* VOP = (const bfr*)(p.ws + O_VOP);
  bfr* YG = (bfr*)(p.ws + O_YG);
  for (int u = blockIdx.x; u < units; u += gridDim.x) {
    const int us = xcd_swz(u, 16);
    int g = us >> 4, mt = (us >> 2) & 3, nt = us & 3;
    int m0 = mt * 128, n0 = nt * 128;
    const bfr* Ug = U2 + (size_t)g * TOK * 16;
    f32x16 acc[2][2];
    zero_acc(acc);
    gemm_main<false>(
        acc, 8,
        [&](int row, int k) {
          int rr = m0 + row;
          int b = rr >> 6, n = rr & 63;
          return Ug + ((size_t)b * LALL + LC + n * TC) * 16 + k;
        },
        [&](int row, int k) {
          int m = n0 + row;
          int t = m >> 4, c = m & 15;
          return KTAB + (((size_t)g * 63 + (t + 31)) * 16 + c) * 16 - (k >> 4) * 256 + (k & 15);
        },
        sm);
    gemm_main<false>(
        acc, 4, [&](int row, int k) { return SIN + ((size_t)g * (NB * NCHL) + m0 + row) * 256 + k; },
        [&](int row, int k) { return VOP + ((size_t)g * 512 + n0 + row) * 256 + k; }, sm);
#pragma unroll
    for (int mi = 0; mi < 2; ++mi)
#pragma unroll
      for (int ni = 0; ni < 2; ++ni) {
        int m = n0 + wn * 64 + ni * 32 + r;
        int t = m >> 4, c = m & 15;
        int ch = g * 16 + c;
        float dd = p.in[I_S5D][ch];
        float uv[16];
#pragma unroll
        for (int i = 0; i < 16; ++i) {
          int rr = m0 + wm * 64 + mi * 32 + crow(i, h);
          int b = rr >> 6, n = rr & 63;
          uv[i] = bf2f(Ug[((size_t)b * LALL + LC + n * TC + t) * 16 + c]);
        }
        SCHED_FENCE();
#pragma unroll
        for (int i = 0; i < 16; ++i) {
          int rr = m0 + wm * 64 + mi * 32 + crow(i, h);
          int b = rr >> 6, n = rr & 63;
          float y = acc[mi][ni][i] + dd * uv[i];
          YG[((size_t)(b * SEQ + n * TC + t)) * 1024 + ch] = f2bf(gelu_tanh(y));
        }
        SCHED_FENCE();
      }
  }
}

DI void phase_o9(const Params& p, char* smem) {
  GemmSmem* sm = (GemmSmem*)smem;
  WAVE_IDS
  const int NT = 8, units = (NLAT / 128) * NT;
  const bfr* YG = (const bfr*)(p.ws + O_YG);
  const bfr* SZ1 = (const bfr*)(p.ws + O_SZ1);
  const bfr* WT = (const bfr*)(p.ws + O_WT_GLU);
  bfr* Y2 = (bfr*)(p.ws + O_Y2);
  for (int u = blockIdx.x; u < units; u += gridDim.x) {
    const int us = xcd_swz(u, NT);
    int mt = us / NT, nt = us - mt * NT;
    int m0 = mt * 128, n0 = nt * 128;
    f32x16 acc[2][2];
    zero_acc(acc);
    gemm_main<false>(
        acc, 16, [&](int row, int k) { return YG + (size_t)(m0 + row) * 1024 + k; },
        [&](int row, int k) { return WT + (size_t)(n0 + row) * 1024 + k; }, sm);
#pragma unroll
    for (int mi = 0; mi < 2; ++mi)
#pragma unroll
      for (int ni = 0; ni < 2; ++ni) {
        int col = n0 + wn * 64 + ni * 32 + r;
        float bg = p.in[I_BGLU][col];
        float yv[16], zv[16];
#pragma unroll
        for (int i = 0; i < 16; ++i) {
          size_t o = (size_t)(m0 + wm * 64 + mi * 32 + crow(i, h)) * 1024 + col;
          yv[i] = bf2f(YG[o]);
          zv[i] = bf2f(SZ1[o]);
        }
        SCHED_FENCE();
#pragma unroll
        for (int i = 0; i < 16; ++i) {
          size_t o = (size_t)(m0 + wm * 64 + mi * 32 + crow(i, h)) * 1024 + col;
          Y2[o] = f2bf(yv[i] * sigmoid_f(acc[mi][ni][i] + bg) * zv[i]);
        }
        SCHED_FENCE();
      }
  }
}

#define XB_TMO      128
#define XB_XCNT(j)  (256  + 64 * (j))
#define XB_XSUB(j)  (1280 + 64 * (j))
#define XB_XGEN(j)  (2304 + 64 * (j))
#define XB_TOP      3328
#define XB_TOPGEN   3392
#define XCD_BAR_WORDS 3456
#define XB_SPIN_CAP (1u << 18)
#define LAS __attribute__((address_space(3)))
DI unsigned xb_ld(unsigned* p) { return __hip_atomic_load(p, __ATOMIC_RELAXED, __HIP_MEMORY_SCOPE_AGENT); }
DI unsigned xb_add(unsigned* p, unsigned v) { return __hip_atomic_fetch_add(p, v, __ATOMIC_RELAXED, __HIP_MEMORY_SCOPE_AGENT); }
DI unsigned xb_xcc_id() { return (unsigned)__builtin_amdgcn_s_getreg((3 << 11) | 20) & 0xFu; }
#define XB_SPIN(cond, bar) do { unsigned _sp = 0; while (cond) { __builtin_amdgcn_s_sleep(1); \
    if ((++_sp & 255u) == 0u) { if (xb_ld(&(bar)[XB_TMO])) break; if (_sp > XB_SPIN_CAP) { atomicAdd(&(bar)[XB_TMO], 1u); break; } } } } while (0)
struct XcdBarrier {
  unsigned* bar;
  unsigned x;
  volatile LAS unsigned* st;
};
DI XcdBarrier xcd_barrier_post(unsigned* bar, volatile LAS unsigned* st) {
  XcdBarrier b;
  b.bar = bar;
  b.x = xb_xcc_id();
  b.st = st;
  if (threadIdx.x == 0) (void)xb_add(&bar[XB_XCNT(b.x)], 1u);
  return b;
}
DI void xcd_barrier_complete(unsigned* bar, unsigned x, unsigned& nloc, unsigned& nx) {
  const unsigned G = gridDim.x * gridDim.y * gridDim.z;
  unsigned sum, cnt, mine, sp = 0u;
  for (;;) {
    sum = 0u; cnt = 0u; mine = 0u;
#pragma unroll
    for (unsigned j = 0; j < 16; ++j) {
      const unsigned c = xb_ld(&bar[XB_XCNT(j)]);
      sum += c;
      cnt += (c > 0u) ? 1u : 0u;
      mine = (j == x) ? c : mine;
    }
    if (sum == G) break;
    __builtin_amdgcn_s_sleep(1);
    if ((++sp & 255u) == 0u) {
      if (xb_ld(&bar[XB_TMO])) break;
      if (sp > XB_SPIN_CAP) { atomicAdd(&bar[XB_TMO], 1u); break; }
    }
  }
  nloc = mine > 0u ? mine : 1u;
  nx = cnt > 0u ? cnt : 1u;
}
DI void xcd_barrier(const XcdBarrier& b) {
  asm volatile("s_waitcnt vmcnt(0)" ::: "memory");
  __syncthreads();
  if (threadIdx.x == 0) {
    unsigned* bar = b.bar;
    __builtin_amdgcn_s_waitcnt(0);
    unsigned nloc = b.st[0], nx = b.st[1];
    if (nloc == 0u) {
      xcd_barrier_complete(bar, b.x, nloc, nx);
      b.st[0] = nloc;
      b.st[1] = nx;
    }
    const unsigned old = xb_add(&bar[XB_XSUB(b.x)], 1u);
    const unsigned gen = old / nloc;
    if (old + 1u == (gen + 1u) * nloc) {
      __builtin_amdgcn_fence(__ATOMIC_RELEASE, "agent");
      asm volatile("s_waitcnt vmcnt(0)" ::: "memory");
      const unsigned og = xb_add(&bar[XB_TOP], 1u);
      const unsigned tg = og / nx;
      if (og + 1u == (tg + 1u) * nx) xb_add(&bar[XB_TOPGEN], 1u);
      else XB_SPIN(xb_ld(&bar[XB_TOPGEN]) == tg, bar);
      __builtin_amdgcn_fence(__ATOMIC_ACQUIRE, "agent");
      xb_add(&bar[XB_XGEN(b.x)], 1u);
      asm volatile("s_waitcnt vmcnt(0)" ::: "memory");
    } else {
      XB_SPIN(xb_ld(&bar[XB_XGEN(b.x)]) == gen, bar);
      __builtin_amdgcn_fence(__ATOMIC_ACQUIRE, "agent");
      asm volatile("s_waitcnt vmcnt(0)" ::: "memory");
    }
  }
  __syncthreads();
}

DI void run_phase(const Params& p, int ph, char* smem) {
  switch (ph) {
#if !defined(ONLY) || ONLY == 0
    case PH_PREP: phase_prep(p, smem); break;
#endif
#if USE_NAIVE
    case PH_N1: phase_n1(p); break;
    case PH_N2: phase_n2(p); break;
    case PH_N3: phase_n3(p); break;
    case PH_N4: phase_n4(p); break;
    case PH_N4B: phase_rowsq(p, 1); break;
    case PH_N5: phase_n5(p); break;
    case PH_N6A: phase_n6(p, 0); break;
    case PH_N6B: phase_n6(p, 1); break;
    case PH_N9: phase_n9(p); break;
    case PH_N10: phase_n10(p); break;
    case PH_N10B: phase_rowsq(p, 2); break;
#endif
#if !defined(ONLY) || ONLY == 1
    case PH_FINAL: phase_final(p); break;
#endif
#if !defined(ONLY) || ONLY == 2
    case PH_O1: phase_o1(p, smem); break;
#endif
#if !defined(ONLY) || ONLY == 3
    case PH_O2: phase_o2(p, smem); break;
#endif
#if !defined(ONLY) || ONLY == 4
    case PH_O3: phase_o3(p, smem); break;
#endif
#if !defined(ONLY) || ONLY == 5
    case PH_O4: phase_oproj<0>(p, smem); break;
#endif
#if !defined(ONLY) || ONLY == 6
    case PH_O5: phase_o5(p, smem); break;
#endif
#if !defined(ONLY) || ONLY == 7
    case PH_O6: phase_o6(p, smem); break;
#endif
#if !defined(ONLY) || ONLY == 8
    case PH_O7: phase_o7(p); break;
#endif
#if !defined(ONLY) || ONLY == 9
    case PH_O8: phase_o8(p, smem); break;
#endif
#if !defined(ONLY) || ONLY == 10
    case PH_O9: phase_o9(p, smem); break;
#endif
#if !defined(ONLY) || ONLY == 11
    case PH_O10: phase_oproj<1>(p, smem); break;
#endif
    default: break;
  }
}

__global__ void __launch_bounds__(256, 2) mega_one(Params p, int ph) {
  __shared__ __attribute__((aligned(16))) char smem[SMEM_BYTES];
  run_phase(p, ph, smem);
}

#if !defined(ONLY) && SINGLE_LAUNCH
__global__ void __launch_bounds__(256, 2) mega(Params p) {
  __shared__ __attribute__((aligned(16))) char smem[SMEM_BYTES];
  __shared__ uint4 xb_words;
  if (threadIdx.x == 0) xb_words = make_uint4(0u, 0u, 0u, 0u);
  __syncthreads();
  if (p.nprog < 0) cg::this_grid().sync();
  const XcdBarrier xb = xcd_barrier_post((unsigned*)(p.ws + O_BAR), (volatile LAS unsigned*)&xb_words);
  cg::grid_group grid = cg::this_grid();
#if !defined(OMIT) || OMIT != 0
  phase_prep(p, smem);
#endif
  xcd_barrier(xb);
#if (DUP >> 0) & 1
  phase_prep(p, smem);
  xcd_barrier(xb);
#endif
#if !defined(OMIT) || OMIT != 1
  phase_o1(p, smem);
#endif
  xcd_barrier(xb);
#if (DUP >> 1) & 1
  phase_o1(p, smem);
  xcd_barrier(xb);
#endif
#if !defined(OMIT) || OMIT != 2
  phase_o2(p, smem);
#endif
  xcd_barrier(xb);
#if (DUP >> 2) & 1
  phase_o2(p, smem);
  xcd_barrier(xb);
#endif
#if !defined(OMIT) || OMIT != 3
  phase_o3(p, smem);
#endif
  xcd_barrier(xb);
#if (DUP >> 3) & 1
  phase_o3(p, smem);
  xcd_barrier(xb);
#endif
#if !defined(OMIT) || OMIT != 4
  phase_oproj<0>(p, smem);
#endif
  xcd_barrier(xb);
#if (DUP >> 4) & 1
  phase_oproj<0>(p, smem);
  xcd_barrier(xb);
#endif
#if !defined(OMIT) || OMIT != 5
  phase_o5(p, smem);
#endif
  xcd_barrier(xb);
#if (DUP >> 5) & 1
  phase_o5(p, smem);
  xcd_barrier(xb);
#endif
#if !defined(OMIT) || OMIT != 6
  phase_o6(p, smem);
#endif
  xcd_barrier(xb);
#if (DUP >> 6) & 1
  phase_o6(p, smem);
  xcd_barrier(xb);
#endif
#if !defined(OMIT) || OMIT != 7
  phase_o7(p);
#endif
  xcd_barrier(xb);
#if (DUP >> 7) & 1
  phase_o7(p);
  xcd_barrier(xb);
#endif
#if !defined(OMIT) || OMIT != 8
  phase_o8(p, smem);
#endif
  xcd_barrier(xb);
#if (DUP >> 8) & 1
  phase_o8(p, smem);
  xcd_barrier(xb);
#endif
#if !defined(OMIT) || OMIT != 9
  phase_o9(p, smem);
#endif
  xcd_barrier(xb);
#if (DUP >> 9) & 1
  phase_o9(p, smem);
  xcd_barrier(xb);
#endif
#if !defined(OMIT) || OMIT != 10
  phase_oproj<1>(p, smem);
#endif
  xcd_barrier(xb);
#if !defined(OMIT) || OMIT != 11
  phase_final(p);
#endif
}
#else
__global__ void mega(Params p) {}
#endif


extern "C" void kernel_launch(void* const* d_in, const int* in_sizes, int n_in, void* d_out, int out_size, void* d_ws,
                              size_t ws_size, hipStream_t stream) {
  static int grid_blocks = 0;
  if (!grid_blocks) {
    int dev = 0, cus = 0, per_cu = 0;
    hipGetDevice(&dev);
    hipDeviceGetAttribute(&cus, hipDeviceAttributeMultiprocessorCount, dev);
#if SINGLE_LAUNCH
    hipOccupancyMaxActiveBlocksPerMultiprocessor(&per_cu, mega, 256, 0);
#else
    hipOccupancyMaxActiveBlocksPerMultiprocessor(&per_cu, mega_one, 256, 0);
#endif
    if (per_cu < 1) per_cu = 1;
    if (per_cu > 2) per_cu = 2;
    grid_blocks = cus * per_cu;
  }
  if (ws_size < WS_NEED || n_in < N_INPUTS) {
    fprintf(stderr, "workspace too small or bad inputs: %zu < %zu\n", ws_size, (size_t)WS_NEED);
    return;
  }
  Params p{};
  for (int i = 0; i < N_INPUTS; ++i) p.in[i] = (const float*)d_in[i];
  p.out = (float*)d_out;
  p.ws = (char*)d_ws;
#ifndef PROG
#define PROG PH_PREP, PH_O1, PH_O2, PH_O3, PH_O4, PH_O5, PH_O6, PH_O7, PH_O8, PH_O9, PH_O10, PH_FINAL
#endif
  const int prog[] = {PROG};
  p.nprog = (int)(sizeof(prog) / sizeof(int));
  for (int i = 0; i < p.nprog; ++i) p.prog[i] = prog[i];
#if SINGLE_LAUNCH
  hipMemsetAsync((char*)d_ws + O_BAR, 0, BAR_BYTES, stream);
  void* args[] = {&p};
  hipError_t e = hipLaunchCooperativeKernel((void*)mega, dim3(grid_blocks), dim3(256), args, 0, stream);
  if (e != hipSuccess) fprintf(stderr, "cooperative launch failed: %s (grid %d)\n", hipGetErrorString(e), grid_blocks);
#else
  for (int i = 0; i < p.nprog; ++i) {
    mega_one<<<dim3(grid_blocks), dim3(256), 0, stream>>>(p, p.prog[i]);
  }
#endif
}
```

Before: 1.163 ms.

## Precompute bf16 normalized activations, double-buffer GEMM tiles, skip unused ktab work

Adds separate phases that turn the modulated RMSNorm inputs into bf16 buffers before the input projections. The GEMMs can then read plain bf16 A tiles instead of normalizing fp32 rows inside the k loop. The GEMM main loop now double-buffers shared-memory tiles with register prefetch that reaches across work units, using a narrower k-tile. Other changes: the layer-1 GEMM skips context columns it does not need, the GLU epilogue is vectorized through shared-memory staging, ktab skips unused directions, final RMSNorm handles two rows per wave, and the naive fallback code is removed. The cost is two extra grid barriers and extra workspace traffic for the materialized bf16 activations.

```diff
diff --git a/kernel.hip b/kernel.hip
--- a/kernel.hip
+++ b/kernel.hip
@@ -55,12 +55,14 @@
 constexpr size_t O_OG = O_VT + al256((size_t)NB * NH * DV * LALL * 2);
 constexpr size_t O_KR = O_OG + al256((size_t)TOK * 1024 * 2);
 constexpr size_t O_END0 = O_KR + al256((size_t)TOK * 32 * 2);
+constexpr size_t O_H0 = O_OG;
 constexpr size_t O_U2 = O_LAYER;
 constexpr size_t O_SZ1 = O_U2 + al256((size_t)64 * TOK * 16 * 2);
 constexpr size_t O_SLOC = O_SZ1 + al256((size_t)NLAT * 1024 * 2);
 constexpr size_t O_SIN = O_SLOC + al256((size_t)64 * (NB * NCH) * 256 * 4);
 constexpr size_t O_YG = O_SIN + al256((size_t)64 * (NB * NCHL) * 256 * 2);
-constexpr size_t O_END1 = O_YG + al256((size_t)NLAT * 1024 * 2);
+constexpr size_t O_H1 = O_YG + al256((size_t)NLAT * 1024 * 2);
+constexpr size_t O_END1 = O_H1 + al256((size_t)TOK * 1024 * 2);
 constexpr size_t O_Y2 = O_SLOC;
 constexpr size_t WS_NEED = (O_END0 > O_END1 ? O_END0 : O_END1);
 static_assert(WS_NEED <= (size_t)256 * 1024 * 1024, "workspace too large");
@@ -161,7 +163,7 @@
 }
 
 enum { PH_PREP = 0, PH_N1, PH_N2, PH_N3, PH_N4, PH_N4B, PH_N5, PH_N6A, PH_N6B, PH_N9, PH_N10, PH_N10B, PH_FINAL,
-       PH_O1, PH_O2, PH_O3, PH_O4, PH_O5, PH_O6, PH_O7, PH_O8, PH_O9, PH_O10, PH_COUNT };
+       PH_O1, PH_O2, PH_O3, PH_O4, PH_O5, PH_O6, PH_O7, PH_O8, PH_O9, PH_O10, PH_H0, PH_H1, PH_COUNT };
 
 constexpr int SMEM_BYTES = 48 * 1024;
 
@@ -248,26 +250,12 @@
   __syncthreads();
 }
 
-DI void prep_rs0(const Params& p, int unit) {
-  const int tidx_ = opaque_tid();
-  int tok = unit * 4 + (tidx_ >> 6);
-  int lane = tidx_ & 63;
-  const float4* r = (const float4*)xrow0(p, tok);
-  float s = 0.f;
-#pragma unroll
-  for (int i = 0; i < 4; ++i) {
-    float4 v = r[lane + 64 * i];
-    s += v.x * v.x + v.y * v.y + v.z * v.z + v.w * v.w;
-  }
-  s = wave_sum(s);
-  if (lane == 0) ((float*)(p.ws + O_RS0))[tok] = rsqrtf(s * (1.f / 1024.f) + EPS);
-}
-
 DI void prep_ktab(const Params& p, int unit, char* smem) {
   const int tidx_ = opaque_tid();
   int g = unit / 7, lg = unit - g * 7;
   float2* E = (float2*)smem;
   int tid = tidx_;
+  const bool use_f = lg >= 3, use_r = lg <= 3;
   for (int i = tid; i < 9 * 128; i += 256) {
     int l = i >> 7, dir = (i >> 6) & 1, pp = i & 63;
     int lag = lg * 9 + l - 31;
@@ -281,7 +269,7 @@
       e.x = wr * fr - wi * fi;
       e.y = wr * fi + wi * fr;
     }
-    E[i] = e;
+    E[(l * 2 + dir) * 64 + pp] = e;
   }
   __syncthreads();
   int c = tid >> 4, c2 = tid & 15;
@@ -289,6 +277,7 @@
 #pragma unroll
   for (int l = 0; l < 9; ++l) acc[l] = 0.f;
   for (int dir = 0; dir < 2; ++dir) {
+    if (dir == 0 ? !use_f : !use_r) continue;
     const float* bre = p.in[I_BRE] + ((size_t)(dir * 64 + g)) * 64 * 16;
     const float* bim = p.in[I_BIM] + ((size_t)(dir * 64 + g)) * 64 * 16;
     const float* cre = p.in[I_CRE] + ((size_t)(dir * 64 + g)) * 16 * 64;
@@ -346,7 +335,7 @@
 
 constexpr int TR_T0 = 8 * 45, TR_T1 = 2 * 48, TR_T2 = 1 * 64, TR_T3 = 256, TR_T4 = 8 * 64, TR_T5 = 256, TR_T6 = 256;
 constexpr int TR_TOTAL = TR_T0 + TR_T1 + TR_T2 + TR_T3 + TR_T4 + TR_T5 + TR_T6;
-constexpr int U_MOD = 384, U_RS0 = TOK / 4, U_KTAB = 64 * 7, U_OPS = 64 * 2 * 64 * 32 / 256;
+constexpr int U_MOD = 384, U_RS0 = 0, U_KTAB = 64 * 7, U_OPS = 64 * 2 * 64 * 32 / 256;
 constexpr int PREP_UNITS = TR_TOTAL + U_MOD + U_RS0 + U_KTAB + U_OPS;
 
 DI void phase_prep(const Params& p, char* smem) {
@@ -366,7 +355,6 @@
       continue;
     }
     v -= TR_TOTAL;
-    if (v < U_RS0) { prep_rs0(p, v); continue; }
     v -= U_RS0;
     if (v < U_KTAB) { prep_ktab(p, v, smem); continue; }
     v -= U_KTAB;
@@ -374,310 +362,44 @@
   }
 }
 
-DI void phase_n1(const Params& p) {
-  const float* W = p.in[I_WIN0];
-  const float* rs0 = (const float*)(p.ws + O_RS0);
-  const float* ng = p.in[I_NORMG];
-  const size_t total = (size_t)TOK * NIN0;
-  for (size_t idx = (size_t)blockIdx.x * 256 + threadIdx.x; idx < total; idx += (size_t)gridDim.x * 256) {
-    int tok = (int)(idx / NIN0), n = (int)(idx - (size_t)tok * NIN0);
-    int b = tok / LALL, pos = tok - b * LALL;
-    bool lat = pos >= LC;
-    const float* xr = xrow0(p, tok);
-    const float* md = modrow(p, 0, tok);
-    float rs = rs0[tok];
-    bool rope = lat && n >= 384 && n < 416;
-    int n2 = rope ? (n ^ 8) : n;
-    float acc = 0.f, acc2 = 0.f;
-    for (int k = 0; k < 1024; ++k) {
-      float h = xr[k] * rs * ng[k] * (1.f + md[1024 + k]) + md[k];
-      acc += h * W[(size_t)k * NIN0 + n];
-      acc2 += h * W[(size_t)k * NIN0 + n2];
-    }
-    if (n < 384) {
-      ((bfr*)(p.ws + O_PC))[(size_t)tok * 384 + n] = f2bf(acc);
-    } else if (n < 416) {
-      int j = n - 384;
-      float v = rope ? rope_apply(j, acc, acc2, pos - LC) : acc;
-      bfr bv = f2bf(v);
-      bfr* K = (bfr*)(p.ws + O_K);
-      for (int h = 0; h < NH; ++h) K[(((size_t)(b * NH + h)) * LALL + pos) * DQK + 64 + j] = bv;
-    } else {
-      ((bfr*)(p.ws + O_SZ0))[(size_t)tok * 1024 + (n - 416)] = f2bf(silu_f(acc));
-    }
-  }
-}
-
-DI void phase_n2(const Params& p) {
-  const int NTOT = 1536 + 2048;
-  const bfr* PC = (const bfr*)(p.ws + O_PC);
-  const size_t total = (size_t)TOK * NTOT;
-  bfr* Q = (bfr*)p.out;
-  bfr* K = (bfr*)(p.ws + O_K);
-  bfr* VT = (bfr*)(p.ws + O_VT);
-  for (size_t idx = (size_t)blockIdx.x * 256 + threadIdx.x; idx < total; idx += (size_t)gridDim.x * 256) {
-    int tok = (int)(idx / NTOT), n = (int)(idx - (size_t)tok * NTOT);
-    int b = tok / LALL, pos = tok - b * LALL;
-    bool lat = pos >= LC;
-    if (n < 1536) {
-      int h = n / 96, d = n - h * 96;
-      bool rope = lat && d >= 64;
-      int n2 = rope ? (n ^ 8) : n;
-      const float* W = p.in[I_WUQ];
-      const float* qn = p.in[I_QNORM];
-      float acc = 0.f, acc2 = 0.f, ss = 0.f;
-      for (int k = 0; k < 256; ++k) {
-        float a = bf2f(PC[(size_t)tok * 384 + k]);
-        ss += a * a;
-        float aw = a * qn[k];
-        acc += aw * W[(size_t)k * 1536 + n];
-        acc2 += aw * W[(size_t)k * 1536 + n2];
-      }
-      float r = rsqrtf(ss * (1.f / 256.f) + EPS);
-      acc *= r; acc2 *= r;
-      float v = rope ? rope_apply(d - 64, acc, acc2, pos - LC) : acc;
-      Q[(((size_t)(b * NH + h)) * LALL + pos) * DQK + d] = f2bf(v * QSCALE);
-    } else {
-      int n3 = n - 1536;
-      int h = n3 / 128, d = n3 - h * 128;
-      const float* W = p.in[I_WUKV];
-      const float* kn = p.in[I_KVNORM];
-      float acc = 0.f, ss = 0.f;
-      for (int k = 0; k < 128; ++k) {
-        float a = bf2f(PC[(size_t)tok * 384 + 256 + k]);
-        ss += a * a;
-        acc += a * kn[k] * W[(size_t)k * 2048 + n3];
-      }
-      acc *= rsqrtf(ss * (1.f / 128.f) + EPS);
-      if (d < 64) K[(((size_t)(b * NH + h)) * LALL + pos) * DQK + d] = f2bf(acc);
-      else VT[(((size_t)(b * NH + h)) * DV + (d - 64)) * LALL + pos] = f2bf(acc);
-    }
-  }
-}
-
-DI void phase_n3(const Params& p) {
-  const bfr* Q = (const bfr*)p.out;
-  const bfr* K = (const bfr*)(p.ws + O_K);
-  const bfr* VT = (const bfr*)(p.ws + O_VT);
-  const bfr* SZ = (const bfr*)(p.ws + O_SZ0);
-  bfr* OG = (bfr*)(p.ws + O_OG);
-  int lane = threadIdx.x & 63;
-  const int total = NB * NH * LALL;
-  for (int w = blockIdx.x * 4 + (threadIdx.x >> 6); w < total; w += gridDim.x * 4) {
-    int bh = w / LALL, pos = w - bh * LALL;
-    int b = bh / NH, h = bh - b * NH;
-    int nk = pos < LC ? LC : LALL;
-    const bfr* q = Q + ((size_t)bh * LALL + pos) * DQK;
-    const bfr* kb = K + (size_t)bh * LALL * DQK;
-    const bfr* vb = VT + (size_t)bh * DV * LALL;
-    float s[36];
-    float mx = -1e30f;
-#pragma unroll
-    for (int i = 0; i < 36; ++i) {
-      int key = i * 64 + lane;
-      float a = -1e30f;
-      if (key < nk) {
-        a = 0.f;
-        const bfr* kr = kb + (size_t)key * DQK;
-        for (int d = 0; d < DQK; ++d) a += bf2f(q[d]) * bf2f(kr[d]);
-      }
-      s[i] = a;
-      mx = fmaxf(mx, a);
-    }
-    mx = wave_max(mx);
-    float l = 0.f;
-    float o[64];
-#pragma unroll
-    for (int d = 0; d < 64; ++d) o[d] = 0.f;
-#pragma unroll
-    for (int i = 0; i < 36; ++i) {
-      int key = i * 64 + lane;
-      if (key < nk) {
-        float pr = exp2f(s[i] - mx);
-        l += pr;
-#pragma unroll
-        for (int d = 0; d < 64; ++d) o[d] += pr * bf2f(vb[(size_t)d * LALL + key]);
-      }
-    }
-    l = wave_sum(l);
-    float mine = 0.f;
-#pragma unroll
-    for (int d = 0; d < 64; ++d) {
-      float t = wave_sum(o[d]);
-      if (lane == d) mine = t;
-    }
-    int tok = b * LALL + pos;
-    float z = bf2f(SZ[(size_t)tok * 1024 + h * 64 + lane]);
-    OG[(size_t)tok * 1024 + h * 64 + lane] = f2bf(mine / l * z);
-  }
-}
-
-DI void phase_n4(const Params& p) {
-  const float* W = p.in[I_WOUT0];
-  const bfr* OG = (const bfr*)(p.ws + O_OG);
-  const size_t total = (size_t)TOK * 1024;
-  for (size_t idx = (size_t)blockIdx.x * 256 + threadIdx.x; idx < total; idx += (size_t)gridDim.x * 256) {
-    int tok = (int)(idx >> 10), n = (int)(idx & 1023);
-    float acc = 0.f;
-    for (int k = 0; k < 1024; ++k) acc += bf2f(OG[(size_t)tok * 1024 + k]) * W[(size_t)k * 1024 + n];
-    float v = xrow0(p, tok)[n] + modrow(p, 0, tok)[2048 + n] * acc;
-    xrow1(p, tok)[n] = v;
-  }
-}
-
-DI void phase_rowsq(const Params& p, int layer) {
-  int lane = threadIdx.x & 63;
-  int nrows = layer == 1 ? TOK : NLAT;
-  float* part = (float*)(p.ws + (layer == 1 ? O_PART1 : O_PART2));
-  for (int r = blockIdx.x * 4 + (threadIdx.x >> 6); r < nrows; r += gridDim.x * 4) {
-    const float4* row = (const float4*)(layer == 1 ? xrow1(p, r) : p.out + (size_t)r * D);
-    float s = 0.f;
-#pragma unroll
-    for (int i = 0; i < 4; ++i) {
-      float4 v = row[lane + 64 * i];
-      s += v.x * v.x + v.y * v.y + v.z * v.z + v.w * v.w;
-    }
-    s = wave_sum(s);
-    if (lane < 16) part[(size_t)lane * nrows + r] = lane == 0 ? s : 0.f;
-  }
-}
 DI float rs_from_part(const float* part, int nrows, int r) {
   float s = 0.f;
 #pragma unroll
   for (int j = 0; j < 16; ++j) s += part[(size_t)j * nrows + r];
   return rsqrtf(s * (1.f / 1024.f) + EPS);
-}
-
-DI void phase_n5(const Params& p) {
-  const float* W = p.in[I_WIN1];
-  const float* ng = p.in[I_NORMG] + 1024;
-  const float* part = (const float*)(p.ws + O_PART1);
-  bfr* U2 = (bfr*)(p.ws + O_U2);
-  bfr* SZ1 = (bfr*)(p.ws + O_SZ1);
-  const size_t total = (size_t)TOK * NIN1;
-  for (size_t idx = (size_t)blockIdx.x * 256 + threadIdx.x; idx < total; idx += (size_t)gridDim.x * 256) {
-    int tok = (int)(idx >> 11), n = (int)(idx & 2047);
-    int b = tok / LALL, pos = tok - b * LALL;
-    bool lat = pos >= LC;
-    if (!lat && n >= 1024) continue;
-    const float* xr = xrow1(p, tok);
-    const float* md = modrow(p, 1, tok);
-    float rs = rs_from_part(part, TOK, tok);
-    float acc = 0.f;
-    for (int k = 0; k < 1024; ++k) {
-      float h = xr[k] * rs * ng[k] * (1.f + md[1024 + k]) + md[k];
-      acc += h * W[(size_t)k * NIN1 + n];
-    }
-    if (n < 1024) U2[((size_t)(n >> 4) * TOK + tok) * 16 + (n & 15)] = f2bf(acc);
-    else SZ1[((size_t)(b * SEQ + pos - LC)) * 1024 + (n - 1024)] = f2bf(silu_f(acc));
-  }
-}
-
-DI void phase_n6(const Params& p, int dir) {
-  int lane = threadIdx.x & 63;
-  const bfr* U2 = (const bfr*)(p.ws + O_U2);
-  bfr* YF = (bfr*)(p.ws + O_Y2);
-  bfr* YG = (bfr*)(p.ws + O_YG);
-  for (int w = blockIdx.x * 4 + (threadIdx.x >> 6); w < NB * 64; w += gridDim.x * 4) {
-    int b = w >> 6, g = w & 63;
-    double dt, ar, ai;
-    float fr, fi, lr, li;
-    s5_disc(p, dir, g, lane, dt, ar, ai, fr, fi);
-    s5_pow(dt, ar, ai, 1, lr, li);
-    float bbr[16], bbi[16], ccr[16], cci[16];
-    const float* bre = p.in[I_BRE] + (((size_t)(dir * 64 + g)) * 64 + lane) * 16;
-    const float* bim = p.in[I_BIM] + (((size_t)(dir * 64 + g)) * 64 + lane) * 16;
-    const float* cre = p.in[I_CRE] + ((size_t)(dir * 64 + g)) * 16 * 64;
-    const float* cim = p.in[I_CIM] + ((size_t)(dir * 64 + g)) * 16 * 64;
-#pragma unroll
-    for (int c = 0; c < 16; ++c) {
-      float br = bre[c], bi = bim[c];
-      bbr[c] = fr * br - fi * bi;
-      bbi[c] = fr * bi + fi * br;
-      ccr[c] = cre[c * 64 + lane];
-      cci[c] = cim[c * 64 + lane];
-    }
-    float sr = 0.f, si = 0.f;
-    const bfr* ub = U2 + ((size_t)g * TOK + (size_t)b * LALL) * 16;
-    for (int step = 0; step < LALL; ++step) {
-      int pos = dir == 0 ? step : (step < LC ? (LC - 1 - step) : (LALL - 1 - (step - LC)));
-      const bfr* ur = ub + (size_t)pos * 16;
-      float ur_f[16];
-      float br = 0.f, bi = 0.f;
-#pragma unroll
-      for (int c = 0; c < 16; ++c) {
-        float uv = bf2f(ur[c]);
-        ur_f[c] = uv;
-        br += bbr[c] * uv;
-        bi += bbi[c] * uv;
-      }
-      float nr = lr * sr - li * si + br;
-      float ni = lr * si + li * sr + bi;
-      sr = nr; si = ni;
-      if (pos >= LC) {
-        float mine = 0.f, myu = 0.f;
-#pragma unroll
-        for (int c = 0; c < 16; ++c) {
-          float t = wave_sum(ccr[c] * sr - cci[c] * si);
-          if (lane == c) { mine = t; myu = ur_f[c]; }
-        }
-        if (lane < 16) {
-          size_t o = ((size_t)(b * SEQ + pos - LC)) * 1024 + g * 16 + lane;
-          if (dir == 0) YF[o] = f2bf(mine);
-          else {
-            float y = bf2f(YF[o]) + mine + p.in[I_S5D][g * 16 + lane] * myu;
-            YG[o] = f2bf(gelu_tanh(y));
-          }
-        }
-      }
-    }
-  }
-}
-
-DI void phase_n9(const Params& p) {
-  const float* W = p.in[I_WGLU];
-  const bfr* YG = (const bfr*)(p.ws + O_YG);
-  const bfr* SZ1 = (const bfr*)(p.ws + O_SZ1);
-  bfr* Y2 = (bfr*)(p.ws + O_Y2);
-  const size_t total = (size_t)NLAT * 1024;
-  for (size_t idx = (size_t)blockIdx.x * 256 + threadIdx.x; idx < total; idx += (size_t)gridDim.x * 256) {
-    int lt = (int)(idx >> 10), n = (int)(idx & 1023);
-    float acc = p.in[I_BGLU][n];
-    for (int k = 0; k < 1024; ++k) acc += bf2f(YG[(size_t)lt * 1024 + k]) * W[(size_t)k * 1024 + n];
-    float y = bf2f(YG[idx]);
-    Y2[idx] = f2bf(y * sigmoid_f(acc) * bf2f(SZ1[idx]));
-  }
-}
-
-DI void phase_n10(const Params& p) {
-  const float* W = p.in[I_WOUT1];
-  const bfr* Y2 = (const bfr*)(p.ws + O_Y2);
-  const float* mod = (const float*)(p.ws + O_MOD);
-  const size_t total = (size_t)NLAT * 1024;
-  for (size_t idx = (size_t)blockIdx.x * 256 + threadIdx.x; idx < total; idx += (size_t)gridDim.x * 256) {
-    int lt = (int)(idx >> 10), n = (int)(idx & 1023);
-    int b = lt >> 11;
-    float acc = 0.f;
-    for (int k = 0; k < 1024; ++k) acc += bf2f(Y2[(size_t)lt * 1024 + k]) * W[(size_t)k * 1024 + n];
-    p.out[idx] = p.out[idx] + mod[((size_t)(9 + b)) * 3072 + 2048 + n] * acc;
-  }
 }
 
 DI void phase_final(const Params& p) {
   const int tidx_ = opaque_tid();
   const float* part = (const float*)(p.ws + O_PART2);
-  const float* fg = p.in[I_FINALG];
+  const float4* g4 = (const float4*)p.in[I_FINALG];
   int lane = tidx_ & 63;
-  for (int r = blockIdx.x * 4 + (tidx_ >> 6); r < NLAT; r += gridDim.x * 4) {
-    float rs = rs_from_part(part, NLAT, r);
-    float4* row = (float4*)(p.out + (size_t)r * D);
-    const float4* g4 = (const float4*)fg;
+  float4 g[4];
+#pragma unroll
+  for (int i = 0; i < 4; ++i) g[i] = g4[lane + 64 * i];
+  for (int r = (blockIdx.x * 4 + (tidx_ >> 6)) * 2; r < NLAT; r += gridDim.x * 8) {
+    float4* row0 = (float4*)(p.out + (size_t)r * D);
+    float4* row1 = row0 + D / 4;
+    float4 v0[4], v1[4];
 #pragma unroll
     for (int i = 0; i < 4; ++i) {
-      float4 v = row[lane + 64 * i];
-      float4 g = g4[lane + 64 * i];
-      v.x *= rs * g.x; v.y *= rs * g.y; v.z *= rs * g.z; v.w *= rs * g.w;
-      row[lane + 64 * i] = v;
+      v0[i] = row0[lane + 64 * i];
+      v1[i] = row1[lane + 64 * i];
+    }
+    float ps = part[(size_t)(lane & 15) * NLAT + r + ((lane >> 4) & 1)];
+    ps += __shfl_xor(ps, 1);
+    ps += __shfl_xor(ps, 2);
+    ps += __shfl_xor(ps, 4);
+    ps += __shfl_xor(ps, 8);
+    const float rs0 = rsqrtf(__shfl(ps, 0) * (1.f / 1024.f) + EPS);
+    const float rs1 = rsqrtf(__shfl(ps, 16) * (1.f / 1024.f) + EPS);
+#pragma unroll
+    for (int i = 0; i < 4; ++i) {
+      float4 a = v0[i], c = v1[i];
+      a.x *= rs0 * g[i].x; a.y *= rs0 * g[i].y; a.z *= rs0 * g[i].z; a.w *= rs0 * g[i].w;
+      c.x *= rs1 * g[i].x; c.y *= rs1 * g[i].y; c.z *= rs1 * g[i].z; c.w *= rs1 * g[i].w;
+      row0[lane + 64 * i] = a;
+      row1[lane + 64 * i] = c;
     }
   }
 }
@@ -694,12 +416,10 @@
 }
 DI int crow(int i, int h) { return (i & 3) + 8 * (i >> 2) + 4 * h; }
 
-constexpr int LDT = 72;
+constexpr int LDT = 40;
 struct GemmSmem {
-  bfr A[128 * LDT];
-  bfr B[128 * LDT];
-  float gs[1024];
-  float sh[1024];
+  bfr A[2][128 * LDT];
+  bfr B[2][128 * LDT];
   float rs[128];
 };
 static_assert(sizeof(GemmSmem) <= SMEM_BYTES, "smem");
@@ -713,127 +433,76 @@
       for (int i = 0; i < 16; ++i) acc[a][b][i] = 0.f;
 }
 
-template <bool AF32, class AAddr, class BAddr>
-DI void gemm_main(f32x16 (&acc)[2][2], int KT, AAddr aaddr, BAddr baddr, GemmSmem* sm) {
+#define GSTAGE_DECL uint4 ga0, ga1, gb0, gb1, gc0, gc1, gd0, gd1
+#define GSTAGE_ARGS ga0, ga1, gb0, gb1, gc0, gc1, gd0, gd1
+#define GSTAGE_PARAMS uint4 &a0, uint4 &a1, uint4 &b0, uint4 &b1, uint4 &c0, uint4 &c1, uint4 &d0, uint4 &d1
+template <class AAddr, class BAddr>
+DI void gemm_prefetch(GSTAGE_PARAMS, AAddr aaddr, BAddr baddr) {
+  const int tid = opaque_tid();
+  const int lrow = tid >> 2, lkc = (tid & 3) * 8;
+  b0 = *(const uint4*)baddr(lrow, lkc);
+  b1 = *(const uint4*)baddr(lrow + 64, lkc);
+  a0 = *(const uint4*)aaddr(lrow, lkc);
+  a1 = *(const uint4*)aaddr(lrow + 64, lkc);
+  d0 = *(const uint4*)baddr(lrow, 32 + lkc);
+  d1 = *(const uint4*)baddr(lrow + 64, 32 + lkc);
+  c0 = *(const uint4*)aaddr(lrow, 32 + lkc);
+  c1 = *(const uint4*)aaddr(lrow + 64, 32 + lkc);
+  SCHED_FENCE();
+}
+template <class AAddr, class BAddr>
+DI void gemm_main(f32x16 (&acc)[2][2], int KT, AAddr aaddr, BAddr baddr, GemmSmem* sm, GSTAGE_PARAMS) {
   const int tid = opaque_tid(), lane = tid & 63, wave = tid >> 6;
   const int wm = wave >> 1, wn = wave & 1, r = lane & 31, h = lane >> 5;
-  uint4 bv0, bv1, bv2, bv3, av0, av1, av2, av3;
-  float4 af0, af1, af2, af3, af4, af5, af6, af7;
-  const int lrow = tid >> 3, lkc = (tid & 7) * 8;
-  const int frow = tid >> 4, fkc = (tid & 15) * 4;
-#define GM_LOAD(KT_)                                                                     \
-  {                                                                                      \
-    const int kk_ = (KT_) * 64;                                                          \
-    bv0 = *(const uint4*)baddr(lrow, kk_ + lkc);                                         \
-    bv1 = *(const uint4*)baddr(lrow + 32, kk_ + lkc);                                    \
-    bv2 = *(const uint4*)baddr(lrow + 64, kk_ + lkc);                                    \
-    bv3 = *(const uint4*)baddr(lrow + 96, kk_ + lkc);                                    \
-    if constexpr (AF32) {                                                                \
-      af0 = *(const float4*)(aaddr(frow) + kk_ + fkc);                                   \
-      af1 = *(const float4*)(aaddr(frow + 16) + kk_ + fkc);                              \
-      af2 = *(const float4*)(aaddr(frow + 32) + kk_ + fkc);                              \
-      af3 = *(const float4*)(aaddr(frow + 48) + kk_ + fkc);                              \
-      af4 = *(const float4*)(aaddr(frow + 64) + kk_ + fkc);                              \
-      af5 = *(const float4*)(aaddr(frow + 80) + kk_ + fkc);                              \
-      af6 = *(const float4*)(aaddr(frow + 96) + kk_ + fkc);                              \
-      af7 = *(const float4*)(aaddr(frow + 112) + kk_ + fkc);                             \
-    } else {                                                                             \
-      av0 = *(const uint4*)aaddr(lrow, kk_ + lkc);                                       \
-      av1 = *(const uint4*)aaddr(lrow + 32, kk_ + lkc);                                  \
-      av2 = *(const uint4*)aaddr(lrow + 64, kk_ + lkc);                                  \
-      av3 = *(const uint4*)aaddr(lrow + 96, kk_ + lkc);                                  \
-    }                                                                                    \
-  }
-#define GM_STF(AF_, ROW_)                                                                \
-  {                                                                                      \
-    float rr_ = sm->rs[ROW_];                                                            \
-    uint2 o_;                                                                            \
-    o_.x = pk2(AF_.x * rr_ * g_.x + s_.x, AF_.y * rr_ * g_.y + s_.y);                    \
-    o_.y = pk2(AF_.z * rr_ * g_.z + s_.z, AF_.w * rr_ * g_.w + s_.w);                    \
-    *(uint2*)(sm->A + (ROW_) * LDT + fkc) = o_;                                          \
-  }
-#define GM_STORE(KT_)                                                                    \
-  {                                                                                      \
-    *(uint4*)(sm->B + lrow * LDT + lkc) = bv0;                                           \
-    *(uint4*)(sm->B + (lrow + 32) * LDT + lkc) = bv1;                                    \
-    *(uint4*)(sm->B + (lrow + 64) * LDT + lkc) = bv2;                                    \
-    *(uint4*)(sm->B + (lrow + 96) * LDT + lkc) = bv3;                                    \
-    if constexpr (AF32) {                                                                \
-      const int k_ = (KT_) * 64 + fkc;                                                   \
-      const float4 g_ = *(const float4*)(sm->gs + k_);                                   \
-      const float4 s_ = *(const float4*)(sm->sh + k_);                                   \
-      GM_STF(af0, frow) GM_STF(af1, frow + 16) GM_STF(af2, frow + 32) GM_STF(af3, frow + 48) \
-      GM_STF(af4, frow + 64) GM_STF(af5, frow + 80) GM_STF(af6, frow + 96) GM_STF(af7, frow + 112) \
-    } else {                                                                             \
-      *(uint4*)(sm->A + lrow * LDT + lkc) = av0;                                         \
-      *(uint4*)(sm->A + (lrow + 32) * LDT + lkc) = av1;                                  \
-      *(uint4*)(sm->A + (lrow + 64) * LDT + lkc) = av2;                                  \
-      *(uint4*)(sm->A + (lrow + 96) * LDT + lkc) = av3;                                  \
-    }                                                                                    \
-  }
-#define GM_COMPUTE()                                                                                           \
-  _Pragma("unroll") for (int ks = 0; ks < 4; ++ks) {                                                           \
+  const int lrow = tid >> 2, lkc = (tid & 3) * 8;
+#define GM_LOAD(KT_, A0, A1, B0, B1)                   \
+  {                                                    \
+    const int kk_ = (KT_) * 32 + lkc;                  \
+    B0 = *(const uint4*)baddr(lrow, kk_);              \
+    B1 = *(const uint4*)baddr(lrow + 64, kk_);         \
+    A0 = *(const uint4*)aaddr(lrow, kk_);              \
+    A1 = *(const uint4*)aaddr(lrow + 64, kk_);         \
+  }
+#define GM_STORE(BUF_, A0, A1, B0, B1)                                  \
+  {                                                                     \
+    *(uint4*)(sm->B[BUF_] + lrow * LDT + lkc) = B0;                     \
+    *(uint4*)(sm->B[BUF_] + (lrow + 64) * LDT + lkc) = B1;              \
+    *(uint4*)(sm->A[BUF_] + lrow * LDT + lkc) = A0;                     \
+    *(uint4*)(sm->A[BUF_] + (lrow + 64) * LDT + lkc) = A1;              \
+  }
+#define GM_COMPUTE(BUF_)                                                                                       \
+  _Pragma("unroll") for (int ks = 0; ks < 2; ++ks) {                                                           \
     bf16x8 a_[2], b_[2];                                                                                       \
     _Pragma("unroll") for (int mi = 0; mi < 2; ++mi)                                                           \
-        a_[mi] = *(const bf16x8*)(sm->A + (wm * 64 + mi * 32 + r) * LDT + ks * 16 + h * 8);                    \
+        a_[mi] = *(const bf16x8*)(sm->A[BUF_] + (wm * 64 + mi * 32 + r) * LDT + ks * 16 + h * 8);              \
     _Pragma("unroll") for (int ni = 0; ni < 2; ++ni)                                                           \
-        b_[ni] = *(const bf16x8*)(sm->B + (wn * 64 + ni * 32 + r) * LDT + ks * 16 + h * 8);                    \
+        b_[ni] = *(const bf16x8*)(sm->B[BUF_] + (wn * 64 + ni * 32 + r) * LDT + ks * 16 + h * 8);              \
     _Pragma("unroll") for (int mi = 0; mi < 2; ++mi)                                                           \
         _Pragma("unroll") for (int ni = 0; ni < 2; ++ni) acc[mi][ni] = MFMA32(a_[mi], b_[ni], acc[mi][ni]);    \
   }
-  if constexpr (AF32) {
-    GM_LOAD(0)
-    for (int kt = 0; kt < KT; ++kt) {
-      GM_STORE(kt)
-      __syncthreads();
-      if (kt + 1 < KT) GM_LOAD(kt + 1)
-      SCHED_FENCE();
-      GM_COMPUTE()
-      __syncthreads();
-    }
-  } else {
-    uint4 cv0, cv1, cv2, cv3, dv0, dv1, dv2, dv3;
-#define GM_LOAD16(KT_, A0, A1, A2, A3, B0, B1, B2, B3)     \
-  {                                                        \
-    const int kk_ = (KT_) * 64 + lkc;                      \
-    B0 = *(const uint4*)baddr(lrow, kk_);                  \
-    B1 = *(const uint4*)baddr(lrow + 32, kk_);             \
-    B2 = *(const uint4*)baddr(lrow + 64, kk_);             \
-    B3 = *(const uint4*)baddr(lrow + 96, kk_);             \
-    A0 = *(const uint4*)aaddr(lrow, kk_);                  \
-    A1 = *(const uint4*)aaddr(lrow + 32, kk_);             \
-    A2 = *(const uint4*)aaddr(lrow + 64, kk_);             \
-    A3 = *(const uint4*)aaddr(lrow + 96, kk_);             \
-  }
-#define GM_STORE16(A0, A1, A2, A3, B0, B1, B2, B3)         \
-  {                                                        \
-    *(uint4*)(sm->B + lrow * LDT + lkc) = B0;              \
-    *(uint4*)(sm->B + (lrow + 32) * LDT + lkc) = B1;       \
-    *(uint4*)(sm->B + (lrow + 64) * LDT + lkc) = B2;       \
-    *(uint4*)(sm->B + (lrow + 96) * LDT + lkc) = B3;       \
-    *(uint4*)(sm->A + lrow * LDT + lkc) = A0;              \
-    *(uint4*)(sm->A + (lrow + 32) * LDT + lkc) = A1;       \
-    *(uint4*)(sm->A + (lrow + 64) * LDT + lkc) = A2;       \
-    *(uint4*)(sm->A + (lrow + 96) * LDT + lkc) = A3;       \
-  }
-    GM_LOAD16(0, av0, av1, av2, av3, bv0, bv1, bv2, bv3)
-    GM_LOAD16(1, cv0, cv1, cv2, cv3, dv0, dv1, dv2, dv3)
+  GM_STORE(0, a0, a1, b0, b1)
+  if (KT > 2) GM_LOAD(2, a0, a1, b0, b1)
+  SCHED_FENCE();
+  __syncthreads();
+  for (int kt = 0; kt < KT; kt += 2) {
+    GM_STORE(1, c0, c1, d0, d1)
+    if (kt + 3 < KT) GM_LOAD(kt + 3, c0, c1, d0, d1)
     SCHED_FENCE();
-    for (int kt = 0; kt < KT; kt += 2) {
-      GM_STORE16(av0, av1, av2, av3, bv0, bv1, bv2, bv3)
-      __syncthreads();
-      if (kt + 2 < KT) GM_LOAD16(kt + 2, av0, av1, av2, av3, bv0, bv1, bv2, bv3)
-      SCHED_FENCE();
-      GM_COMPUTE()
-      __syncthreads();
-      GM_STORE16(cv0, cv1, cv2, cv3, dv0, dv1, dv2, dv3)
-      __syncthreads();
-      if (kt + 3 < KT) GM_LOAD16(kt + 3, cv0, cv1, cv2, cv3, dv0, dv1, dv2, dv3)
-      SCHED_FENCE();
-      GM_COMPUTE()
-      __syncthreads();
-    }
-  }
+    GM_COMPUTE(0)
+    __syncthreads();
+    if (kt + 2 < KT) GM_STORE(0, a0, a1, b0, b1)
+    if (kt + 4 < KT) GM_LOAD(kt + 4, a0, a1, b0, b1)
+    SCHED_FENCE();
+    GM_COMPUTE(1)
+    __syncthreads();
+  }
+}
+
+template <class AAddr, class BAddr>
+DI void gemm_full(f32x16 (&acc)[2][2], int KT, AAddr aaddr, BAddr baddr, GemmSmem* sm) {
+  GSTAGE_DECL;
+  gemm_prefetch(GSTAGE_ARGS, aaddr, baddr);
+  gemm_main(acc, KT, aaddr, baddr, sm, GSTAGE_ARGS);
 }
 
 DI float transpose_reduce16(float (&v)[16], int lane) {
@@ -871,44 +540,102 @@
   return keep + __shfl_xor(send, 1);
 }
 
+DI void stage_half(const f32x16 (&acc)[2][2], int mi, float* wl, float4 (&v)[8], int lane) {
+  const int r = lane & 31, h = lane >> 5;
+#pragma unroll
+  for (int ni = 0; ni < 2; ++ni)
+#pragma unroll
+    for (int i = 0; i < 16; ++i) wl[crow(i, h) * 64 + ni * 32 + r] = acc[mi][ni][i];
+  asm volatile("s_waitcnt lgkmcnt(0)" ::: "memory");
+#pragma unroll
+  for (int c = 0; c < 8; ++c) v[c] = *(const float4*)(wl + (c * 4 + (lane >> 4)) * 64 + (lane & 15) * 4);
+  asm volatile("s_waitcnt lgkmcnt(0)" ::: "memory");
+}
+DI float4 bf4_to_f4(uint2 u) {
+  return make_float4(__uint_as_float(u.x << 16), __uint_as_float(u.x & 0xffff0000u), __uint_as_float(u.y << 16),
+                     __uint_as_float(u.y & 0xffff0000u));
+}
+DI uint2 f4_to_bf4(float4 f) { return make_uint2(pk2(f.x, f.y), pk2(f.z, f.w)); }
+
 #define WAVE_IDS                                              \
   const int tid = opaque_tid(), lane = tid & 63, wave = tid >> 6; \
   const int wm = wave >> 1, wn = wave & 1, r = lane & 31, h = lane >> 5; \
   (void)wm; (void)wn; (void)r; (void)h;
+
+template <int LAYER>
+DI void phase_hconv(const Params& p) {
+  const int tid = opaque_tid(), lane = tid & 63;
+  bfr* H = (bfr*)(p.ws + (LAYER == 0 ? O_H0 : O_H1));
+  const float4* ng4 = (const float4*)(p.in[I_NORMG] + LAYER * 1024);
+  for (int tok = (blockIdx.x * 4 + (tid >> 6)) * 2; tok < TOK; tok += gridDim.x * 8) {
+    const float4* xr0 = (const float4*)(LAYER == 0 ? xrow0(p, tok) : (const float*)xrow1(p, tok));
+    const float4* xr1 = xr0 + 256;
+    const float4* md4 = (const float4*)modrow(p, LAYER, tok);
+    float4 x0[4], x1[4], gm[4], sh[4];
+#pragma unroll
+    for (int i = 0; i < 4; ++i) {
+      x0[i] = xr0[lane + 64 * i];
+      x1[i] = xr1[lane + 64 * i];
+      float4 gv = ng4[lane + 64 * i];
+      float4 sc = md4[256 + lane + 64 * i];
+      sh[i] = md4[lane + 64 * i];
+      gm[i] = make_float4(gv.x * (1.f + sc.x), gv.y * (1.f + sc.y), gv.z * (1.f + sc.z), gv.w * (1.f + sc.w));
+    }
+    float s0 = 0.f, s1 = 0.f;
+#pragma unroll
+    for (int i = 0; i < 4; ++i) {
+      s0 += x0[i].x * x0[i].x + x0[i].y * x0[i].y + x0[i].z * x0[i].z + x0[i].w * x0[i].w;
+      s1 += x1[i].x * x1[i].x + x1[i].y * x1[i].y + x1[i].z * x1[i].z + x1[i].w * x1[i].w;
+    }
+    s0 = wave_sum(s0);
+    s1 = wave_sum(s1);
+    const float r0 = rsqrtf(s0 * (1.f / 1024.f) + EPS), r1 = rsqrtf(s1 * (1.f / 1024.f) + EPS);
+#pragma unroll
+    for (int i = 0; i < 4; ++i) {
+      uint2 o0, o1;
+      o0.x = pk2(x0[i].x * r0 * gm[i].x + sh[i].x, x0[i].y * r0 * gm[i].y + sh[i].y);
+      o0.y = pk2(x0[i].z * r0 * gm[i].z + sh[i].z, x0[i].w * r0 * gm[i].w + sh[i].w);
+      o1.x = pk2(x1[i].x * r1 * gm[i].x + sh[i].x, x1[i].y * r1 * gm[i].y + sh[i].y);
+      o1.y = pk2(x1[i].z * r1 * gm[i].z + sh[i].z, x1[i].w * r1 * gm[i].w + sh[i].w);
+      *(uint2*)(H + (size_t)tok * 1024 + (lane + 64 * i) * 4) = o0;
+      *(uint2*)(H + (size_t)(tok + 1) * 1024 + (lane + 64 * i) * 4) = o1;
+    }
+  }
+}
 
 DI void phase_o1(const Params& p, char* smem) {
   GemmSmem* sm = (GemmSmem*)smem;
   WAVE_IDS
   const int NT = 12, units = (TOK / 128) * NT;
   const bfr* WT = (const bfr*)(p.ws + O_WT_IN0);
-  const float* RS0 = (const float*)(p.ws + O_RS0);
   bfr* PC = (bfr*)(p.ws + O_PC);
   bfr* SZ0 = (bfr*)(p.ws + O_SZ0);
   bfr* KRb = (bfr*)(p.ws + O_KR);
+  const bfr* Ah = (const bfr*)(p.ws + O_H0);
+  auto Aof = [&](int m0) { return [=](int row, int k) { return Ah + (size_t)(m0 + row) * 1024 + k; }; };
+  auto Bof = [&](int n0) {
+    return [=](int row, int k) {
+      int n = n0 + row;
+      n = n < NIN0 ? n : NIN0 - 1;
+      return WT + (size_t)n * 1024 + k;
+    };
+  };
+  GSTAGE_DECL;
+  if ((int)blockIdx.x < units) {
+    const int us = xcd_swz(blockIdx.x, NT);
+    gemm_prefetch(GSTAGE_ARGS, Aof((us / NT) * 128), Bof((us % NT) * 128));
+  }
   for (int u = blockIdx.x; u < units; u += gridDim.x) {
     const int us = xcd_swz(u, NT);
     int mt = us / NT, nt = us - mt * NT;
     int m0 = mt * 128, n0 = nt * 128;
-    __syncthreads();
-    const float* md = modrow(p, 0, m0);
-    const float* ng = p.in[I_NORMG];
-    for (int k = tid; k < 1024; k += 256) {
-      sm->gs[k] = ng[k] * (1.f + md[1024 + k]);
-      sm->sh[k] = md[k];
-    }
-    if (tid < 128) sm->rs[tid] = RS0[m0 + tid];
-    __syncthreads();
-    const float* abase = xrow0(p, m0);
     f32x16 acc[2][2];
     zero_acc(acc);
-    gemm_main<true>(
-        acc, 16, [&](int row) { return abase + (size_t)row * 1024; },
-        [&](int row, int k) {
-          int n = n0 + row;
-          n = n < NIN0 ? n : NIN0 - 1;
-          return WT + (size_t)n * 1024 + k;
-        },
-        sm);
+    gemm_main(acc, 32, Aof(m0), Bof(n0), sm, GSTAGE_ARGS);
+    if (u + (int)gridDim.x < units) {
+      const int us1 = xcd_swz(u + gridDim.x, NT);
+      gemm_prefetch(GSTAGE_ARGS, Aof((us1 / NT) * 128), Bof((us1 % NT) * 128));
+    }
     int b = m0 / LALL, pos0 = m0 - b * LALL;
     bool lat = pos0 >= LC;
 #pragma unroll
@@ -947,8 +674,12 @@
   bfr* Q = (bfr*)p.out;
   bfr* Kb = (bfr*)(p.ws + O_K);
   bfr* VT = (bfr*)(p.ws + O_VT);
-  for (int u = blockIdx.x; u < UQ + UKV; u += gridDim.x) {
-    const int us = xcd_swz(u, 28);
+  const int total = UQ + UKV;
+  const int per_blk = (total + gridDim.x - 1) / gridDim.x;
+  const int u_beg = blockIdx.x * per_blk;
+  const int u_end = u_beg + per_blk < total ? u_beg + per_blk : total;
+  int prev_key = -1;
+  for (int us = u_beg; us < u_end; ++us) {
     int mt = us / 28, rem = us - mt * 28;
     bool isq = rem < 12;
     int nt = isq ? rem : rem - 12;
@@ -956,8 +687,10 @@
     int Kd = isq ? 256 : 128;
     int aoff = isq ? 0 : 256;
     const bfr* WT = (const bfr*)(p.ws + (isq ? O_WT_UQ : O_WT_UKV));
-    __syncthreads();
-    {
+    const int key = mt * 2 + (isq ? 0 : 1);
+    if (key != prev_key) {
+      prev_key = key;
+      __syncthreads();
       int row = tid >> 1, half = tid & 1;
       const bfr* ap = PC + (size_t)(m0 + row) * 384 + aoff + half * (Kd / 2);
       float ss = 0.f;
@@ -972,12 +705,12 @@
       }
       ss += __shfl_xor(ss, 1);
       if (half == 0) sm->rs[row] = rsqrtf(ss / (float)Kd + EPS);
-    }
-    __syncthreads();
+      __syncthreads();
+    }
     f32x16 acc[2][2];
     zero_acc(acc);
-    gemm_main<false>(
-        acc, Kd / 64, [&](int row, int k) { return PC + (size_t)(m0 + row) * 384 + aoff + k; },
+    gemm_full(
+        acc, Kd / 32, [&](int row, int k) { return PC + (size_t)(m0 + row) * 384 + aoff + k; },
         [&](int row, int k) { return WT + (size_t)(n0 + row) * Kd + k; }, sm);
     int b = m0 / LALL, pos0 = m0 - b * LALL;
     bool lat = pos0 >= LC;
@@ -1204,15 +937,24 @@
   const bfr* Ab = (const bfr*)(p.ws + (LAYER == 0 ? O_OG : O_Y2));
   const bfr* WT = (const bfr*)(p.ws + (LAYER == 0 ? O_WT_OUT0 : O_WT_OUT1));
   float* part = (float*)(p.ws + (LAYER == 0 ? O_PART1 : O_PART2));
+  auto Aof = [&](int m0) { return [=](int row, int k) { return Ab + (size_t)(m0 + row) * 1024 + k; }; };
+  auto Bof = [&](int n0) { return [=](int row, int k) { return WT + (size_t)(n0 + row) * 1024 + k; }; };
+  GSTAGE_DECL;
+  if ((int)blockIdx.x < units) {
+    const int us = xcd_swz(blockIdx.x, NT);
+    gemm_prefetch(GSTAGE_ARGS, Aof((us / NT) * 128), Bof((us % NT) * 128));
+  }
   for (int u = blockIdx.x; u < units; u += gridDim.x) {
     const int us = xcd_swz(u, NT);
     int mt = us / NT, nt = us - mt * NT;
     int m0 = mt * 128, n0 = nt * 128;
     f32x16 acc[2][2];
     zero_acc(acc);
-    gemm_main<false>(
-        acc, 16, [&](int row, int k) { return Ab + (size_t)(m0 + row) * 1024 + k; },
-        [&](int row, int k) { return WT + (size_t)(n0 + row) * 1024 + k; }, sm);
+    gemm_main(acc, 32, Aof(m0), Bof(n0), sm, GSTAGE_ARGS);
+    if (u + (int)gridDim.x < units) {
+      const int us1 = xcd_swz(u + gridDim.x, NT);
+      gemm_prefetch(GSTAGE_ARGS, Aof((us1 / NT) * 128), Bof((us1 % NT) * 128));
+    }
     const float* xin;
     float* xout;
     const float* gt;
@@ -1248,46 +990,59 @@
         }
         SCHED_FENCE();
       }
-      float t = transpose_reduce16(sq, lane);
-      t += __shfl_xor(t, 16);
-      if (((lane >> 4) & 1) == mi) tot = t;
+      if (LAYER == 1) {
+        float t = transpose_reduce16(sq, lane);
+        t += __shfl_xor(t, 16);
+        if (((lane >> 4) & 1) == mi) tot = t;
+      }
     }
     int idx = lane & 31;
     int row = m0 + wm * 64 + (idx >> 4) * 32 + crow(idx & 15, h);
-    part[(size_t)(nt * 2 + wn) * NROWS + row] = tot;
+    if (LAYER == 1) part[(size_t)(nt * 2 + wn) * NROWS + row] = tot;
   }
 }
 
 DI void phase_o5(const Params& p, char* smem) {
   GemmSmem* sm = (GemmSmem*)smem;
   WAVE_IDS
-  const int NT = 16, units = (TOK / 128) * NT;
+  const int ULAT = (NLAT / 128) * 16, units = ULAT + (NB * LC / 128) * 8;
   const bfr* WT = (const bfr*)(p.ws + O_WT_IN1);
-  const float* part = (const float*)(p.ws + O_PART1);
   bfr* U2 = (bfr*)(p.ws + O_U2);
   bfr* SZ1 = (bfr*)(p.ws + O_SZ1);
+  const bfr* Ah = (const bfr*)(p.ws + O_H1);
+  auto coords = [&](int u, int& m0, int& n0) {
+    if (u < ULAT) {
+      const int us = xcd_swz(u, 16);
+      int mtl = us >> 4;
+      m0 = (mtl >> 4) * LALL + LC + (mtl & 15) * 128;
+      n0 = (us & 15) * 128;
+    } else {
+      const int us = xcd_swz(u - ULAT, 8);
+      int mtc = us >> 3;
+      m0 = (mtc >> 1) * LALL + (mtc & 1) * 128;
+      n0 = (us & 7) * 128;
+    }
+  };
+  auto Aof = [&](int m0) { return [=](int row, int k) { return Ah + (size_t)(m0 + row) * 1024 + k; }; };
+  auto Bof = [&](int n0) { return [=](int row, int k) { return WT + (size_t)(n0 + row) * 1024 + k; }; };
+  GSTAGE_DECL;
+  if ((int)blockIdx.x < units) {
+    int m1, n1;
+    coords(blockIdx.x, m1, n1);
+    gemm_prefetch(GSTAGE_ARGS, Aof(m1), Bof(n1));
+  }
   for (int u = blockIdx.x; u < units; u += gridDim.x) {
-    const int us = xcd_swz(u, NT);
-    int mt = us / NT, nt = us - mt * NT;
-    int m0 = mt * 128, n0 = nt * 128;
+    int m0, n0;
+    coords(u, m0, n0);
     int b = m0 / LALL, pos0 = m0 - b * LALL;
-    bool lat = pos0 >= LC;
-    if (!lat && nt >= 8) continue;
-    __syncthreads();
-    const float* md = modrow(p, 1, m0);
-    const float* ng = p.in[I_NORMG] + 1024;
-    for (int k = tid; k < 1024; k += 256) {
-      sm->gs[k] = ng[k] * (1.f + md[1024 + k]);
-      sm->sh[k] = md[k];
-    }
-    if (tid < 128) sm->rs[tid] = rs_from_part(part, TOK, m0 + tid);
-    __syncthreads();
-    const float* abase = xrow1(p, m0);
     f32x16 acc[2][2];
     zero_acc(acc);
-    gemm_main<true>(
-        acc, 16, [&](int row) { return abase + (size_t)row * 1024; },
-        [&](int row, int k) { return WT + (size_t)(n0 + row) * 1024 + k; }, sm);
+    gemm_main(acc, 32, Aof(m0), Bof(n0), sm, GSTAGE_ARGS);
+    if (u + (int)gridDim.x < units) {
+      int m1, n1;
+      coords(u + gridDim.x, m1, n1);
+      gemm_prefetch(GSTAGE_ARGS, Aof(m1), Bof(n1));
+    }
 #pragma unroll
     for (int mi = 0; mi < 2; ++mi)
 #pragma unroll
@@ -1323,8 +1078,8 @@
     const bfr* Bg = WST + (size_t)g * 256 * 512;
     f32x16 acc[2][2];
     zero_acc(acc);
-    gemm_main<false>(
-        acc, 8,
+    gemm_full(
+        acc, 16,
         [&](int row, int k) {
           int rr = m0 + row;
           rr = rr < NROW ? rr : NROW - 1;
@@ -1394,8 +1149,8 @@
     const bfr* Ug = U2 + (size_t)g * TOK * 16;
     f32x16 acc[2][2];
     zero_acc(acc);
-    gemm_main<false>(
-        acc, 8,
+    gemm_full(
+        acc, 16,
         [&](int row, int k) {
           int rr = m0 + row;
           int b = rr >> 6, n = rr & 63;
@@ -1407,8 +1162,8 @@
           return KTAB + (((size_t)g * 63 + (t + 31)) * 16 + c) * 16 - (k >> 4) * 256 + (k & 15);
         },
         sm);
-    gemm_main<false>(
-        acc, 4, [&](int row, int k) { return SIN + ((size_t)g * (NB * NCHL) + m0 + row) * 256 + k; },
+    gemm_full(
+        acc, 8, [&](int row, int k) { return SIN + ((size_t)g * (NB * NCHL) + m0 + row) * 256 + k; },
         [&](int row, int k) { return VOP + ((size_t)g * 512 + n0 + row) * 256 + k; }, sm);
 #pragma unroll
     for (int mi = 0; mi < 2; ++mi)
@@ -1446,36 +1201,53 @@
   const bfr* SZ1 = (const bfr*)(p.ws + O_SZ1);
   const bfr* WT = (const bfr*)(p.ws + O_WT_GLU);
   bfr* Y2 = (bfr*)(p.ws + O_Y2);
+  auto Aof = [&](int m0) { return [=](int row, int k) { return YG + (size_t)(m0 + row) * 1024 + k; }; };
+  auto Bof = [&](int n0) { return [=](int row, int k) { return WT + (size_t)(n0 + row) * 1024 + k; }; };
+  GSTAGE_DECL;
+  if ((int)blockIdx.x < units) {
+    const int us = xcd_swz(blockIdx.x, NT);
+    gemm_prefetch(GSTAGE_ARGS, Aof((us / NT) * 128), Bof((us % NT) * 128));
+  }
   for (int u = blockIdx.x; u < units; u += gridDim.x) {
     const int us = xcd_swz(u, NT);
     int mt = us / NT, nt = us - mt * NT;
     int m0 = mt * 128, n0 = nt * 128;
     f32x16 acc[2][2];
     zero_acc(acc);
-    gemm_main<false>(
-        acc, 16, [&](int row, int k) { return YG + (size_t)(m0 + row) * 1024 + k; },
-        [&](int row, int k) { return WT + (size_t)(n0 + row) * 1024 + k; }, sm);
-#pragma unroll
-    for (int mi = 0; mi < 2; ++mi)
-#pragma unroll
-      for (int ni = 0; ni < 2; ++ni) {
-        int col = n0 + wn * 64 + ni * 32 + r;
-        float bg = p.in[I_BGLU][col];
-        float yv[16], zv[16];
-#pragma unroll
-        for (int i = 0; i < 16; ++i) {
-          size_t o = (size_t)(m0 + wm * 64 + mi * 32 + crow(i, h)) * 1024 + col;
-          yv[i] = bf2f(YG[o]);
-          zv[i] = bf2f(SZ1[o]);
-        }
-        SCHED_FENCE();
-#pragma unroll
-        for (int i = 0; i < 16; ++i) {
-          size_t o = (size_t)(m0 + wm * 64 + mi * 32 + crow(i, h)) * 1024 + col;
-          Y2[o] = f2bf(yv[i] * sigmoid_f(acc[mi][ni][i] + bg) * zv[i]);
-        }
-        SCHED_FENCE();
+    gemm_main(acc, 32, Aof(m0), Bof(n0), sm, GSTAGE_ARGS);
+    if (u + (int)gridDim.x < units) {
+      const int us1 = xcd_swz(u + gridDim.x, NT);
+      gemm_prefetch(GSTAGE_ARGS, Aof((us1 / NT) * 128), Bof((us1 % NT) * 128));
+    }
+    float* wl = (float*)sm + wave * 2048;
+    const int ccol = n0 + wn * 64 + (lane & 15) * 4;
+    const float4 bg = *(const float4*)(p.in[I_BGLU] + ccol);
+#pragma unroll
+    for (int mi = 0; mi < 2; ++mi) {
+      float4 v[8];
+      stage_half(acc, mi, wl, v, lane);
+      uint2 yv[8], zv[8];
+#pragma unroll
+      for (int c = 0; c < 8; ++c) {
+        size_t o = (size_t)(m0 + wm * 64 + mi * 32 + c * 4 + (lane >> 4)) * 1024 + ccol;
+        yv[c] = *(const uint2*)(YG + o);
+        zv[c] = *(const uint2*)(SZ1 + o);
       }
+      SCHED_FENCE();
+#pragma unroll
+      for (int c = 0; c < 8; ++c) {
+        size_t o = (size_t)(m0 + wm * 64 + mi * 32 + c * 4 + (lane >> 4)) * 1024 + ccol;
+        float4 y = bf4_to_f4(yv[c]), z = bf4_to_f4(zv[c]);
+        float4 ov;
+        ov.x = y.x * sigmoid_f(v[c].x + bg.x) * z.x;
+        ov.y = y.y * sigmoid_f(v[c].y + bg.y) * z.y;
+        ov.z = y.z * sigmoid_f(v[c].z + bg.z) * z.z;
+        ov.w = y.w * sigmoid_f(v[c].w + bg.w) * z.w;
+        *(uint2*)(Y2 + o) = f4_to_bf4(ov);
+      }
+      SCHED_FENCE();
+    }
+    __syncthreads();
   }
 }
 
@@ -1566,19 +1338,6 @@
 #if !defined(ONLY) || ONLY == 0
     case PH_PREP: phase_prep(p, smem); break;
 #endif
-#if USE_NAIVE
-    case PH_N1: phase_n1(p); break;
-    case PH_N2: phase_n2(p); break;
-    case PH_N3: phase_n3(p); break;
-    case PH_N4: phase_n4(p); break;
-    case PH_N4B: phase_rowsq(p, 1); break;
-    case PH_N5: phase_n5(p); break;
-    case PH_N6A: phase_n6(p, 0); break;
-    case PH_N6B: phase_n6(p, 1); break;
-    case PH_N9: phase_n9(p); break;
-    case PH_N10: phase_n10(p); break;
-    case PH_N10B: phase_rowsq(p, 2); break;
-#endif
 #if !defined(ONLY) || ONLY == 1
     case PH_FINAL: phase_final(p); break;
 #endif
@@ -1612,6 +1371,8 @@
 #if !defined(ONLY) || ONLY == 11
     case PH_O10: phase_oproj<1>(p, smem); break;
 #endif
+    case PH_H0: phase_hconv<0>(p); break;
+    case PH_H1: phase_hconv<1>(p); break;
     default: break;
   }
 }
@@ -1638,6 +1399,8 @@
   phase_prep(p, smem);
   xcd_barrier(xb);
 #endif
+  phase_hconv<0>(p);
+  xcd_barrier(xb);
 #if !defined(OMIT) || OMIT != 1
   phase_o1(p, smem);
 #endif
@@ -1670,6 +1433,8 @@
   phase_oproj<0>(p, smem);
   xcd_barrier(xb);
 #endif
+  phase_hconv<1>(p);
+  xcd_barrier(xb);
 #if !defined(OMIT) || OMIT != 5
   phase_o5(p, smem);
 #endif
@@ -1748,7 +1513,7 @@
   p.out = (float*)d_out;
   p.ws = (char*)d_ws;
 #ifndef PROG
-#define PROG PH_PREP, PH_O1, PH_O2, PH_O3, PH_O4, PH_O5, PH_O6, PH_O7, PH_O8, PH_O9, PH_O10, PH_FINAL
+#define PROG PH_PREP, PH_H0, PH_O1, PH_O2, PH_O3, PH_O4, PH_H1, PH_O5, PH_O6, PH_O7, PH_O8, PH_O9, PH_O10, PH_FINAL
 #endif
   const int prog[] = {PROG};
   p.nprog = (int)(sizeof(prog) / sizeof(int));
```

Result: faster. 1.114 ms (-4.2%).
